# Kernel optimization log

Measured on AMD Instinct MI355X. Metric: run time of the kernel, lower is better.

## Reference

```python
"""Hybrid streaming-encoder residual block (DEPTH layers).

Each layer = [parallel-branch token-mixer sub-layer] + [SwiGLU channel-mixer sub-layer].
Both sub-layers use sandwich RMSNorm (pre and post) and adaLN shift/scale/gate
modulation computed from the per-sequence conditioning vector c.
Token-mixer branches (run on the same normalised, modulated input):
  A) Griffin recurrent branch: causal width-4 depthwise conv -> RG-LRU scan, times GeLU gate branch
  B) multi-scale causal pooling (windows 2/4/8/16 over 4 channel groups, PoolFormer pool-minus-identity)
Each branch is projected to D_MODEL, merged by per-channel sigmoid gates computed from the input,
then one output projection.
Inputs: x (BATCH, SEQ, D_MODEL), c (BATCH, D_MODEL), per-layer parameters with leading DEPTH axis.
Output: (BATCH, SEQ, D_MODEL).
"""
import jax, jax.numpy as jnp
from jax import lax

D_MODEL = 4096
BATCH = 2
SEQ = 8192
DEPTH = 1


RMS_EPS = 1e-6
LRU_WIDTH = D_MODEL
LRU_HEADS = 16
LRU_HEAD_DIM = LRU_WIDTH // LRU_HEADS
CONV_WIDTH = 4
LRU_C = 8.0
POOL_WINDOWS = (2, 4, 8, 16)
POOL_GROUPS = len(POOL_WINDOWS)
POOL_WIDTH = D_MODEL
POOL_GROUP_DIM = POOL_WIDTH // POOL_GROUPS
N_BRANCHES = 2
IN_WIDTH = 2 * LRU_WIDTH + POOL_WIDTH + N_BRANCHES * D_MODEL
D_FF = -(-8 * D_MODEL // (3 * 256)) * 256
N_MOD = 6


def _rmsnorm(x, g):
    x32 = x.astype(jnp.float32)
    y = x32 * lax.rsqrt(jnp.mean(x32 * x32, axis=-1, keepdims=True) + RMS_EPS)
    return y.astype(x.dtype) * g


def _modulate(u, shift, scale):
    return u * (1 + scale[:, None, :]) + shift[:, None, :]


def _causal_depthwise_conv(x, w, b):
    S = x.shape[1]
    xp = jnp.pad(x, ((0, 0), (CONV_WIDTH - 1, 0), (0, 0)))
    y = b
    for k in range(CONV_WIDTH):
        y = y + w[k] * xp[:, k:k + S]
    return y


def _block_diag_linear(x, w, b):
    B, S, _ = x.shape
    xh = x.reshape(B, S, LRU_HEADS, LRU_HEAD_DIM)
    return jnp.einsum('bshi,hij->bshj', xh, w).reshape(B, S, LRU_WIDTH) + b


def _rg_lru(x, w_a, b_a, w_x, b_x, lam):
    B, S, _ = x.shape
    r = jax.nn.sigmoid(_block_diag_linear(x, w_a, b_a).astype(jnp.float32))
    i = jax.nn.sigmoid(_block_diag_linear(x, w_x, b_x).astype(jnp.float32))
    log_a = -LRU_C * r * jax.nn.softplus(-lam.astype(jnp.float32))
    a = jnp.exp(log_a)
    u = jnp.sqrt(-jnp.expm1(2.0 * log_a)) * (i * x.astype(jnp.float32))

    def step(h, inp):
        a_t, u_t = inp
        h = a_t * h + u_t
        return h, h

    h0 = jnp.zeros((B, LRU_WIDTH), jnp.float32)
    _, hs = lax.scan(step, h0, (jnp.swapaxes(a, 0, 1), jnp.swapaxes(u, 0, 1)))
    return jnp.swapaxes(hs, 0, 1).astype(x.dtype)


def _multiscale_pool(p, pool_w, pool_scale):
    B, S, _ = p.shape
    p32 = p.astype(jnp.float32).reshape(B, S, POOL_GROUPS, POOL_GROUP_DIM)
    cs = jnp.cumsum(p32, axis=1)
    t = jnp.arange(S)
    outs = []
    for g, w in enumerate(POOL_WINDOWS):
        csg = cs[:, :, g]
        prev = jnp.pad(csg, ((0, 0), (w, 0), (0, 0)))[:, :S]
        cnt = jnp.minimum(t + 1, w).astype(jnp.float32)[None, :, None]
        outs.append((csg - prev) / cnt)
    pooled = (jnp.stack(outs, axis=2) - p32).astype(p.dtype)
    mixed = jnp.einsum('bsgi,gij->bsgj', pooled, pool_w).reshape(B, S, POOL_WIDTH)
    return mixed * pool_scale


def _normal(k, shape, fan_in):
    return jax.random.normal(k, shape, jnp.float32) * (fan_in ** -0.5)


def setup_inputs(seed: int = 0) -> dict:
    key = jax.random.key(seed)
    ks = jax.random.split(key, 24)
    L = DEPTH
    u = jax.random.uniform(ks[11], (L, LRU_WIDTH), jnp.float32, 0.9, 0.999)
    a0 = u ** (1.0 / LRU_C)
    lru_lambda = jnp.log(a0) - jnp.log1p(-a0)
    return {
        "x": jax.random.normal(ks[0], (BATCH, SEQ, D_MODEL), jnp.float32),
        "c": jax.random.normal(ks[1], (BATCH, D_MODEL), jnp.float32),
        "w_ada": _normal(ks[2], (L, D_MODEL, N_MOD * D_MODEL), D_MODEL),
        "b_ada": 0.02 * jax.random.normal(ks[3], (L, N_MOD * D_MODEL), jnp.float32),
        "g_mix_pre": 1.0 + 0.05 * jax.random.normal(ks[4], (L, D_MODEL), jnp.float32),
        "g_mix_post": 1.0 + 0.05 * jax.random.normal(ks[5], (L, D_MODEL), jnp.float32),
        "w_in": _normal(ks[6], (L, D_MODEL, IN_WIDTH), D_MODEL),
        "conv_w": _normal(ks[7], (L, CONV_WIDTH, LRU_WIDTH), CONV_WIDTH),
        "conv_b": 0.02 * jax.random.normal(ks[8], (L, LRU_WIDTH), jnp.float32),
        "w_rg_a": _normal(ks[9], (L, LRU_HEADS, LRU_HEAD_DIM, LRU_HEAD_DIM), LRU_HEAD_DIM),
        "b_rg_a": 0.02 * jax.random.normal(ks[10], (L, LRU_WIDTH), jnp.float32),
        "w_rg_x": _normal(ks[12], (L, LRU_HEADS, LRU_HEAD_DIM, LRU_HEAD_DIM), LRU_HEAD_DIM),
        "b_rg_x": 0.02 * jax.random.normal(ks[13], (L, LRU_WIDTH), jnp.float32),
        "lru_lambda": lru_lambda,
        "pool_w": _normal(ks[14], (L, POOL_GROUPS, POOL_GROUP_DIM, POOL_GROUP_DIM), POOL_GROUP_DIM),
        "pool_scale": 1.0 + 0.1 * jax.random.normal(ks[15], (L, POOL_WIDTH), jnp.float32),
        "w_branch_lru": _normal(ks[16], (L, LRU_WIDTH, D_MODEL), LRU_WIDTH),
        "w_branch_pool": _normal(ks[17], (L, POOL_WIDTH, D_MODEL), POOL_WIDTH),
        "w_o": _normal(ks[18], (L, D_MODEL, D_MODEL), D_MODEL),
        "g_ffn_pre": 1.0 + 0.05 * jax.random.normal(ks[19], (L, D_MODEL), jnp.float32),
        "g_ffn_post": 1.0 + 0.05 * jax.random.normal(ks[20], (L, D_MODEL), jnp.float32),
        "w_gate_up": _normal(ks[21], (L, D_MODEL, 2 * D_FF), D_MODEL),
        "w_down": _normal(ks[22], (L, D_FF, D_MODEL), D_FF),
    }


def reference(x, c, w_ada, b_ada, g_mix_pre, g_mix_post, w_in, conv_w, conv_b,
              w_rg_a, b_rg_a, w_rg_x, b_rg_x, lru_lambda, pool_w, pool_scale,
              w_branch_lru, w_branch_pool, w_o, g_ffn_pre, g_ffn_post, w_gate_up, w_down):
    splits = [LRU_WIDTH, 2 * LRU_WIDTH, 2 * LRU_WIDTH + POOL_WIDTH,
              2 * LRU_WIDTH + POOL_WIDTH + D_MODEL]
    c_act = jax.nn.silu(c)
    for l in range(DEPTH):
        mod = c_act @ w_ada[l] + b_ada[l]
        sh_m, sc_m, gt_m, sh_f, sc_f, gt_f = jnp.split(mod, N_MOD, axis=-1)

        u = _modulate(_rmsnorm(x, g_mix_pre[l]), sh_m, sc_m)
        proj = u @ w_in[l]
        xr, gr, xp, m_lru, m_pool = jnp.split(proj, splits, axis=-1)
        xr = _causal_depthwise_conv(xr, conv_w[l], conv_b[l])
        y_lru = _rg_lru(xr, w_rg_a[l], b_rg_a[l], w_rg_x[l], b_rg_x[l], lru_lambda[l]) * jax.nn.gelu(gr)
        y_pool = _multiscale_pool(xp, pool_w[l], pool_scale[l])
        merged = (jax.nn.sigmoid(m_lru) * (y_lru @ w_branch_lru[l])
                  + jax.nn.sigmoid(m_pool) * (y_pool @ w_branch_pool[l]))
        y = merged @ w_o[l]
        x = x + gt_m[:, None, :] * _rmsnorm(y, g_mix_post[l])

        u = _modulate(_rmsnorm(x, g_ffn_pre[l]), sh_f, sc_f)
        gate, up = jnp.split(u @ w_gate_up[l], 2, axis=-1)
        y = (jax.nn.silu(gate) * up) @ w_down[l]
        x = x + gt_f[:, None, :] * _rmsnorm(y, g_ffn_post[l])
    return x
```

## Files before the change

kernel.hip:

```cpp
#include <hip/hip_runtime.h>
#include <cstdio>
#include <cstdint>

#ifndef MK_N_LAUNCHES
#define MK_N_LAUNCHES 1
#endif

namespace pg8 {
#define PG8_LAS __attribute__((address_space(3)))
typedef unsigned short bf16_t;
typedef short bf16x8 __attribute__((ext_vector_type(8)));
typedef float f32x4 __attribute__((ext_vector_type(4)));
typedef unsigned u32x4 __attribute__((ext_vector_type(4)));
typedef unsigned u32x2 __attribute__((ext_vector_type(2)));
constexpr int BM = 256, BK = 64, HALF = 128, HTB = HALF * BK * 2  , STAGE_BYTES = 8 * HTB, NXCD = 8, WGM = 8;

__host__ __device__ __forceinline__ int lds_byte(int r, int c) { const int st = (r >> 4) * 2 + (c >> 5), rr = r & 15, cc = c & 31, ob = rr * 64 + cc * 2; return st * 1024 + (ob ^ (((ob >> 9) & 1) << 5)); }
__host__ __device__ __forceinline__ void stage_rc(int b, int& R, int& C) { const int st = b / 1024, sb = b % 1024, swz = sb ^ (((sb >> 9) & 1) << 5); R = (st >> 1) * 16 + swz / 64; C = (st & 1) * 32 + (swz % 64) / 2; }
__host__ __device__ __forceinline__ int perm32(int rho) { const int n = rho >> 4, i = rho & 15; return 8 * (i >> 2) + 4 * n + (i & 3); }

struct Unit { int pm, pn; };
struct Gemm { const bf16_t* A; const bf16_t* Bt; int M, N, K, lda, ldb, agshift; };

struct StaticOrder {
    int nM, nN, nwg, G, c;
    __host__ __device__ void init(int M, int N, int G_, int c_) { nM = M / BM; nN = N / BM; nwg = nM * nN; G = G_; c = c_; }
    __host__ __device__ bool next(int i, Unit& u) const {
        const long L = (long)i * G + c; if (L >= nwg) return false;
        int wgid = (int)L; { const int q = nwg / NXCD, r = nwg % NXCD, xcd = wgid % NXCD, off = wgid / NXCD; wgid = (xcd < r ? xcd * (q + 1) : r * (q + 1) + (xcd - r) * q) + off; }
        const int nig = WGM * nN, gid = wgid / nig, fm = gid * WGM, gsz = (nM - fm) < WGM ? (nM - fm) : WGM;
        u.pm = fm + ((wgid % nig) % gsz); u.pn = (wgid % nig) / gsz; return true;
    }
    __device__ __forceinline__ void a_ready(const Unit&) const {}
    __device__ __forceinline__ void done(const Unit&) const {}
};

__device__ __forceinline__ unsigned cvt_pk_bf16(float lo, float hi) { unsigned r; asm volatile("v_cvt_pk_bf16_f32 %0, %1, %2" : "=v"(r) : "v"(lo), "v"(hi)); return r; }
__device__ __forceinline__ float bf_lo(unsigned w) { return __uint_as_float(w << 16); }
__device__ __forceinline__ float bf_hi(unsigned w) { return __uint_as_float(w & 0xffff0000u); }
__device__ __forceinline__ float fast_rcp(float x) { return __builtin_amdgcn_rcpf(x); }
__device__ __forceinline__ float fast_exp(float x) { return __builtin_amdgcn_exp2f(x * 1.44269504088896f); }
__device__ __forceinline__ float sigmoidf_(float x) { return fast_rcp(1.0f + fast_exp(-x)); }
__device__ __forceinline__ float siluf_(float x) { return x * sigmoidf_(x); }
__device__ __forceinline__ float gelu_tanh_(float x) { const float z = 1.5957691216057308f * (x + 0.044715f * x * x * x); return x * sigmoidf_(z); }

struct EpiPlain {
    static constexpr bool PERM = true;
    bf16_t* O; int ldc;
    __device__ __forceinline__ void operator()(const f32x4 (&acc)[2][2][4][2], const Unit& u, int wr, int wc, int fr, int fq) const {
        const int row0 = u.pm * BM + wr * 64 + fr, col0 = u.pn * BM + wc * 32 + 8 * fq;
#pragma unroll
        for (int ai = 0; ai < 2; ++ai)
#pragma unroll
            for (int m = 0; m < 4; ++m) { bf16_t* rowp = O + (size_t)(row0 + ai * HALF + m * 16) * ldc + col0;
#pragma unroll
                for (int bj = 0; bj < 2; ++bj) { const f32x4 v0 = acc[ai][bj][m][0], v1 = acc[ai][bj][m][1];
                    u32x4 w; w.x = cvt_pk_bf16(v0[0], v0[1]); w.y = cvt_pk_bf16(v0[2], v0[3]); w.z = cvt_pk_bf16(v1[0], v1[1]); w.w = cvt_pk_bf16(v1[2], v1[3]);
                    *(u32x4*)(rowp + bj * HALF) = w; } }
    }
};
struct EpiScale {
    static constexpr bool PERM = true;
    bf16_t* O; int ldc; const float* scale;
    __device__ __forceinline__ void operator()(const f32x4 (&acc)[2][2][4][2], const Unit& u, int wr, int wc, int fr, int fq) const {
        const int row0 = u.pm * BM + wr * 64 + fr, col0 = u.pn * BM + wc * 32 + 8 * fq;
        f32x4 sv[2][2];
#pragma unroll
        for (int bj = 0; bj < 2; ++bj)
#pragma unroll
            for (int n = 0; n < 2; ++n) sv[bj][n] = *(const f32x4*)(scale + col0 + bj * HALF + 4 * n);
#pragma unroll
        for (int ai = 0; ai < 2; ++ai)
#pragma unroll
            for (int m = 0; m < 4; ++m) { bf16_t* rowp = O + (size_t)(row0 + ai * HALF + m * 16) * ldc + col0;
#pragma unroll
                for (int bj = 0; bj < 2; ++bj) { const f32x4 v0 = acc[ai][bj][m][0] * sv[bj][0], v1 = acc[ai][bj][m][1] * sv[bj][1];
                    u32x4 w; w.x = cvt_pk_bf16(v0[0], v0[1]); w.y = cvt_pk_bf16(v0[2], v0[3]); w.z = cvt_pk_bf16(v1[0], v1[1]); w.w = cvt_pk_bf16(v1[2], v1[3]);
                    *(u32x4*)(rowp + bj * HALF) = w; } }
    }
};
template <bool ADD> struct EpiGate {
    static constexpr bool PERM = true;
    bf16_t* O; int ldc; const bf16_t* Gt; int ldg;
    __device__ __forceinline__ void operator()(const f32x4 (&acc)[2][2][4][2], const Unit& u, int wr, int wc, int fr, int fq) const {
        const int row0 = u.pm * BM + wr * 64 + fr, col0 = u.pn * BM + wc * 32 + 8 * fq;
#pragma unroll
        for (int ai = 0; ai < 2; ++ai)
#pragma unroll
            for (int m = 0; m < 4; ++m) { const size_t row = (size_t)(row0 + ai * HALF + m * 16); bf16_t* rowp = O + row * ldc + col0; const bf16_t* gp = Gt + row * ldg + col0;
#pragma unroll
                for (int bj = 0; bj < 2; ++bj) { const u32x4 g = *(const u32x4*)(gp + bj * HALF); const f32x4 v0 = acc[ai][bj][m][0], v1 = acc[ai][bj][m][1];
                    float o[8];
                    o[0] = sigmoidf_(bf_lo(g.x)) * v0[0]; o[1] = sigmoidf_(bf_hi(g.x)) * v0[1]; o[2] = sigmoidf_(bf_lo(g.y)) * v0[2]; o[3] = sigmoidf_(bf_hi(g.y)) * v0[3];
                    o[4] = sigmoidf_(bf_lo(g.z)) * v1[0]; o[5] = sigmoidf_(bf_hi(g.z)) * v1[1]; o[6] = sigmoidf_(bf_lo(g.w)) * v1[2]; o[7] = sigmoidf_(bf_hi(g.w)) * v1[3];
                    if (ADD) { const u32x4 p = *(const u32x4*)(rowp + bj * HALF);
                        o[0] += bf_lo(p.x); o[1] += bf_hi(p.x); o[2] += bf_lo(p.y); o[3] += bf_hi(p.y); o[4] += bf_lo(p.z); o[5] += bf_hi(p.z); o[6] += bf_lo(p.w); o[7] += bf_hi(p.w); }
                    u32x4 w; w.x = cvt_pk_bf16(o[0], o[1]); w.y = cvt_pk_bf16(o[2], o[3]); w.z = cvt_pk_bf16(o[4], o[5]); w.w = cvt_pk_bf16(o[6], o[7]);
                    *(u32x4*)(rowp + bj * HALF) = w; }
                asm volatile("" ::: "memory"); }
    }
};
struct EpiSwiglu {
    static constexpr bool PERM = true;
    bf16_t* O; int ldc;
    __device__ __forceinline__ void operator()(const f32x4 (&acc)[2][2][4][2], const Unit& u, int wr, int wc, int fr, int fq) const {
        const int row0 = u.pm * BM + wr * 64 + fr, col0 = u.pn * HALF + wc * 32 + 8 * fq;
#pragma unroll
        for (int ai = 0; ai < 2; ++ai)
#pragma unroll
            for (int m = 0; m < 4; ++m) { bf16_t* rowp = O + (size_t)(row0 + ai * HALF + m * 16) * ldc + col0;
                const f32x4 g0 = acc[ai][0][m][0], g1 = acc[ai][0][m][1], u0 = acc[ai][1][m][0], u1 = acc[ai][1][m][1];
                u32x4 w; w.x = cvt_pk_bf16(siluf_(g0[0]) * u0[0], siluf_(g0[1]) * u0[1]); w.y = cvt_pk_bf16(siluf_(g0[2]) * u0[2], siluf_(g0[3]) * u0[3]);
                w.z = cvt_pk_bf16(siluf_(g1[0]) * u1[0], siluf_(g1[1]) * u1[1]); w.w = cvt_pk_bf16(siluf_(g1[2]) * u1[2], siluf_(g1[3]) * u1[3]);
                *(u32x4*)rowp = w; }
    }
};
struct EpiRg {
    static constexpr bool PERM = false;
    const bf16_t* XC; unsigned* AU; const float* b_a; const float* b_x; const float* sp8; int ldx;
    __device__ __forceinline__ void operator()(const f32x4 (&acc)[2][2][4][2], const Unit& u, int wr, int wc, int fr, int fq) const {
        const int row0 = u.pm * BM + wr * 64 + fr, chb = u.pn * HALF + wc * 32 + 4 * fq;
#pragma unroll
        for (int n = 0; n < 2; ++n) { const int ch = chb + 16 * n;
            const f32x4 ba = *(const f32x4*)(b_a + ch), bx = *(const f32x4*)(b_x + ch), sp = *(const f32x4*)(sp8 + ch);
#pragma unroll
            for (int ai = 0; ai < 2; ++ai)
#pragma unroll
                for (int m = 0; m < 4; ++m) { const size_t row = (size_t)(row0 + ai * HALF + m * 16);
                    const u32x2 xw = *(const u32x2*)(XC + row * ldx + ch);
                    const float xv[4] = {bf_lo(xw.x), bf_hi(xw.x), bf_lo(xw.y), bf_hi(xw.y)};
                    const f32x4 rp = acc[ai][0][m][n] + ba, ip = acc[ai][1][m][n] + bx;
                    unsigned w[4];
#pragma unroll
                    for (int j = 0; j < 4; ++j) { const float r = sigmoidf_(rp[j]), ig = sigmoidf_(ip[j]); const float la = sp[j] * r, x2 = la + la;
                        const float poly = x2 * (1.0f + x2 * (0.5f + x2 * (0.16666667f + x2 * (0.041666668f + x2 * (0.0083333338f + x2 * 0.0013888889f)))));
                        const float em1 = (x2 > -0.25f) ? poly : (fast_exp(x2) - 1.0f);
                        const float mult = __builtin_sqrtf(fmaxf(-em1, 0.0f));
                        w[j] = cvt_pk_bf16(la, mult * ig * xv[j]); }
                    u32x4 o; o.x = w[0]; o.y = w[1]; o.z = w[2]; o.w = w[3];
                    *(u32x4*)(AU + row * ldx + ch) = o;
                    asm volatile("" ::: "memory"); __builtin_amdgcn_sched_barrier(0); } }
    }
};

template <class Epi, class Sched, bool ALIGN_EPI = false, bool SP2 = false>
__device__ __forceinline__ void gemm_phase(PG8_LAS unsigned char* lds, const Gemm g, const Sched& S, const Epi& E) {
    const int tid = threadIdx.x, wid = __builtin_amdgcn_readfirstlane(tid >> 6), lane = tid & 63, wr = wid >> 2, wc = wid & 3, fr = lane & 15, fq = lane >> 4;
    const int K = g.K, nt = K / BK;
    unsigned voffA[2], voffB[2];
#pragma unroll
    for (int i = 0; i < 2; ++i) { int R, C; stage_rc(tid * 16 + i * 8192, R, C); const int Rb = Epi::PERM ? ((R & ~31) + perm32(R & 31)) : R;
        voffA[i] = (unsigned)(R * g.lda + C) * 2u; voffB[i] = (unsigned)(Rb * g.ldb + C) * 2u; }
    const size_t kstep = (size_t)(BK * 2);
    const size_t hstepA = (size_t)HALF * g.lda * 2, hstepB = (size_t)HALF * g.ldb * 2;
    const size_t tstepA = 2 * hstepA, tstepB = 2 * hstepB;
    const unsigned ldsw = (unsigned)wid * 1024u;
    const int aoff = lds_byte(wr * 64 + fr, fq * 8), boff = lds_byte(wc * 32 + fr, fq * 8);
#define PG8_SA(b, h) (((b) * 2 + (h)) * HTB)
#define PG8_SB(b, h) ((4 + (b) * 2 + (h)) * HTB)
#define PG8_STAGE(bufoff, gbase, voff) do { _Pragma("unroll") for (int _i = 0; _i < 2; ++_i) \
        __builtin_amdgcn_global_load_lds((const unsigned*)((const char*)(gbase) + (voff)[_i]), (PG8_LAS unsigned*)(lds + (bufoff) + ldsw + _i * 8192), 16, 0, 0); } while (0)
#define PG8_LDA(dst, b, h) do { _Pragma("unroll") for (int m = 0; m < 4; ++m) _Pragma("unroll") for (int k = 0; k < 2; ++k) dst[m][k] = *(const PG8_LAS bf16x8*)(lds + PG8_SA(b, h) + aoff + m * 2048 + k * 1024); } while (0)
#define PG8_LDB(dst, b, h) do { _Pragma("unroll") for (int n = 0; n < 2; ++n) _Pragma("unroll") for (int k = 0; k < 2; ++k) dst[n][k] = *(const PG8_LAS bf16x8*)(lds + PG8_SB(b, h) + boff + n * 2048 + k * 1024); } while (0)
#define PG8_MMA(ai, bj, At, Bt) do { __builtin_amdgcn_s_setprio(1); _Pragma("unroll") for (int m = 0; m < 4; ++m) _Pragma("unroll") for (int n = 0; n < 2; ++n) _Pragma("unroll") for (int k = 0; k < 2; ++k) \
        acc[ai][bj][m][n] = __builtin_amdgcn_mfma_f32_16x16x32_bf16(Bt[n][k], At[m][k], acc[ai][bj][m][n], 0, 0, 0); __builtin_amdgcn_s_setprio(0); } while (0)
#define PG8_WAIT_V(n) asm volatile("s_waitcnt vmcnt(" #n ")" ::: "memory")
#define PG8_WAIT_L(n) asm volatile("s_waitcnt lgkmcnt(" #n ")" ::: "memory")
#define PG8_BAR __builtin_amdgcn_s_barrier()
#define PG8_SCHED __builtin_amdgcn_sched_barrier(0)
#define PG8_ABASE(u) ((const char*)g.A + (size_t)(u).pm * tstepA + (size_t)((u).pn >> g.agshift) * (size_t)K * 2)
#define PG8_BBASE(u) ((const char*)g.Bt + (size_t)(u).pn * tstepB)
    Unit cur, nxt; int ui = 0;
    if (!S.next(0, cur)) return;
    f32x4 acc[2][2][4][2];
#pragma unroll
    for (int a = 0; a < 2; ++a)
#pragma unroll
        for (int b = 0; b < 2; ++b)
#pragma unroll
            for (int m = 0; m < 4; ++m)
#pragma unroll
                for (int n = 0; n < 2; ++n) acc[a][b][m][n] = (f32x4){0.f, 0.f, 0.f, 0.f};
    bf16x8 At[4][2], B0[2][2], B1[2][2];
    const char* cA = PG8_ABASE(cur); const char* cB = PG8_BBASE(cur);
    S.a_ready(cur);
    if constexpr (SP2) {
        PG8_STAGE(PG8_SB(0, 0), cB, voffB); PG8_STAGE(PG8_SB(0, 1), cB + hstepB, voffB); PG8_STAGE(PG8_SA(0, 0), cA, voffA); PG8_STAGE(PG8_SA(0, 1), cA + hstepA, voffA);
        if (wr == 1) PG8_BAR;
        PG8_WAIT_V(2); PG8_BAR;
        PG8_STAGE(PG8_SB(1, 0), cB + kstep, voffB); PG8_STAGE(PG8_SA(1, 0), cA + kstep, voffA); PG8_STAGE(PG8_SB(1, 1), cB + hstepB + kstep, voffB);
        PG8_WAIT_V(6); PG8_BAR;
    } else {
        PG8_STAGE(PG8_SB(0, 0), cB, voffB); PG8_STAGE(PG8_SA(0, 0), cA, voffA); PG8_STAGE(PG8_SB(0, 1), cB + hstepB, voffB); PG8_STAGE(PG8_SA(0, 1), cA + hstepA, voffA);
        if (wr == 1) PG8_BAR;
        PG8_WAIT_V(4); PG8_BAR;
        PG8_STAGE(PG8_SB(1, 0), cB + kstep, voffB); PG8_STAGE(PG8_SA(1, 0), cA + kstep, voffA); PG8_STAGE(PG8_SB(1, 1), cB + hstepB + kstep, voffB);
        PG8_WAIT_V(6); PG8_BAR;
    }
    for (;;) {
        const bool has_next = S.next(ui + 1, nxt);
        const char* nA = has_next ? PG8_ABASE(nxt) : cA; const char* nB = has_next ? PG8_BBASE(nxt) : cB;
#pragma unroll 1
        for (int t = 0; t < nt; t += 2) {
            const bool last = (t == nt - 2);
            const char* a1 = cA + (size_t)(t + 1) * kstep;
            const char* a2 = last ? nA : cA + (size_t)(t + 2) * kstep; const char* b2 = last ? nB : cB + (size_t)(t + 2) * kstep;
            const char* a3 = a2 + kstep; const char* b3 = b2 + kstep;
            if (last && has_next) S.a_ready(nxt);
            if constexpr (SP2) {
            PG8_LDB(B0, 0, 0); PG8_LDB(B1, 0, 1); PG8_SCHED; PG8_LDA(At, 0, 0); PG8_STAGE(PG8_SA(1, 1), a1 + hstepA, voffA);
            PG8_WAIT_V(8); PG8_WAIT_L(0); PG8_BAR; PG8_MMA(0, 0, At, B0); PG8_MMA(0, 1, At, B1); PG8_BAR; PG8_SCHED;
            PG8_LDA(At, 0, 1); PG8_STAGE(PG8_SB(0, 0), b2, voffB); PG8_STAGE(PG8_SB(0, 1), b2 + hstepB, voffB); PG8_STAGE(PG8_SA(0, 0), a2, voffA);
            PG8_WAIT_V(8); PG8_WAIT_L(0); PG8_BAR; PG8_MMA(1, 0, At, B0); PG8_MMA(1, 1, At, B1); PG8_BAR; PG8_SCHED;
            PG8_LDB(B0, 1, 0); PG8_LDB(B1, 1, 1); PG8_SCHED; PG8_LDA(At, 1, 0); PG8_STAGE(PG8_SA(0, 1), a2 + hstepA, voffA);
            PG8_WAIT_V(8); PG8_WAIT_L(0); PG8_BAR; PG8_MMA(0, 0, At, B0); PG8_MMA(0, 1, At, B1); PG8_BAR; PG8_SCHED;
            PG8_LDA(At, 1, 1); PG8_STAGE(PG8_SB(1, 0), b3, voffB); PG8_STAGE(PG8_SB(1, 1), b3 + hstepB, voffB); PG8_STAGE(PG8_SA(1, 0), a3, voffA);
            PG8_WAIT_V(8); PG8_WAIT_L(0); PG8_BAR; PG8_MMA(1, 0, At, B0); PG8_MMA(1, 1, At, B1); PG8_BAR; PG8_SCHED;
            } else {
            PG8_LDB(B0, 0, 0); PG8_SCHED; PG8_LDA(At, 0, 0); PG8_STAGE(PG8_SA(1, 1), a1 + hstepA, voffA);
            PG8_WAIT_L(8); PG8_BAR; PG8_WAIT_L(0); PG8_MMA(0, 0, At, B0); PG8_BAR; PG8_SCHED;
            PG8_LDB(B1, 0, 1); PG8_STAGE(PG8_SB(0, 0), b2, voffB);
            PG8_BAR; PG8_WAIT_L(0); PG8_MMA(0, 1, At, B1); PG8_BAR;
            PG8_LDA(At, 0, 1); PG8_STAGE(PG8_SA(0, 0), a2, voffA);
            PG8_BAR; PG8_WAIT_L(0); PG8_MMA(1, 0, At, B0); PG8_BAR; PG8_SCHED;
            PG8_STAGE(PG8_SB(0, 1), b2 + hstepB, voffB);
            PG8_WAIT_V(6); PG8_BAR; PG8_MMA(1, 1, At, B1); PG8_BAR;
            PG8_LDB(B0, 1, 0); PG8_SCHED; PG8_LDA(At, 1, 0); PG8_STAGE(PG8_SA(0, 1), a2 + hstepA, voffA);
            PG8_WAIT_L(8); PG8_BAR; PG8_WAIT_L(0); PG8_MMA(0, 0, At, B0); PG8_BAR; PG8_SCHED;
            PG8_LDB(B1, 1, 1); PG8_STAGE(PG8_SB(1, 0), b3, voffB);
            PG8_BAR; PG8_WAIT_L(0); PG8_MMA(0, 1, At, B1); PG8_BAR;
            PG8_LDA(At, 1, 1); PG8_STAGE(PG8_SA(1, 0), a3, voffA);
            PG8_BAR; PG8_WAIT_L(0); PG8_MMA(1, 0, At, B0); PG8_BAR; PG8_SCHED;
            PG8_STAGE(PG8_SB(1, 1), b3 + hstepB, voffB);
            PG8_WAIT_V(6); PG8_BAR; PG8_MMA(1, 1, At, B1); PG8_BAR;
            }
        }
        if constexpr (ALIGN_EPI) { if (wr == 0) PG8_BAR; }
        E(acc, cur, wr, wc, fr, fq); S.done(cur);
        if (!has_next) break;
#pragma unroll
        for (int a = 0; a < 2; ++a)
#pragma unroll
            for (int b = 0; b < 2; ++b)
#pragma unroll
                for (int m = 0; m < 4; ++m)
#pragma unroll
                    for (int n = 0; n < 2; ++n) acc[a][b][m][n] = (f32x4){0.f, 0.f, 0.f, 0.f};
        cur = nxt; cA = nA; cB = nB; ++ui;
        if constexpr (ALIGN_EPI) { if (wr == 1) PG8_BAR; }
    }
    PG8_WAIT_V(0);
    if constexpr (!ALIGN_EPI) { if (wr == 0) PG8_BAR; }
    PG8_BAR;
#undef PG8_SA
#undef PG8_SB
#undef PG8_STAGE
#undef PG8_LDA
#undef PG8_LDB
#undef PG8_MMA
#undef PG8_WAIT_V
#undef PG8_WAIT_L
#undef PG8_BAR
#undef PG8_SCHED
#undef PG8_ABASE
#undef PG8_BBASE
}
}

constexpr int NWAVES = 8;
constexpr int N_LAUNCHES = MK_N_LAUNCHES;
constexpr int NPH = 13;
constexpr int BATCH = 2, SEQ = 8192, D = 4096, M = BATCH * SEQ;
constexpr int NIN = 5 * D;
constexpr int DFF = 11008, NGU = 2 * DFF;
constexpr int NMOD = 6 * D;
constexpr int HEADS = 16, HD = 256, PGRP = 4, PGD = 1024;
constexpr float RMS_EPS = 1e-6f;
constexpr int SCAN_T = 256, SCAN_NC = SEQ / SCAN_T;

constexpr size_t MiB = 1u << 20;
constexpr size_t WS_CTL = 0, CTL_ZERO_BYTES = 1 * MiB;
constexpr size_t WS_MOD = 1 * MiB;
constexpr size_t WS_SP8 = WS_MOD + 256 * 1024;
constexpr size_t WS_CP = WS_MOD + 512 * 1024;
constexpr size_t WS_WRG = 2 * MiB;
constexpr size_t WS_WPOOL = 6 * MiB;
constexpr size_t WS_WBL = 14 * MiB;
constexpr size_t WS_WBP = 46 * MiB;
constexpr size_t WS_WO = 78 * MiB;
constexpr size_t WS_WIN = 110 * MiB;
constexpr size_t WS_XC = 110 * MiB;
constexpr size_t WS_MERGED = 110 * MiB;
constexpr size_t WS_SCANC = 240 * MiB;
constexpr size_t WS_U = 270 * MiB;
constexpr size_t WS_POOLED = 270 * MiB;
constexpr size_t WS_PROJ = 398 * MiB;
constexpr size_t WS_WGU = 398 * MiB;
constexpr size_t WS_WDN = 570 * MiB;
constexpr size_t WS_H = 656 * MiB;
constexpr size_t WS_AU = 1038 * MiB;
constexpr size_t WS_Y = 1038 * MiB;
constexpr size_t WS_Y2 = 1166 * MiB;
constexpr size_t WS_YL = 1294 * MiB;
constexpr size_t WS_YP = 1422 * MiB;
constexpr size_t WS_END = 1550 * MiB;
static_assert(WS_WIN + (size_t)NIN * D * 2 <= WS_U && WS_SCANC + 2 * MiB <= WS_U && WS_XC + (size_t)M * D * 2 <= WS_SCANC, "ws map 1");
static_assert(WS_U + (size_t)M * D * 2 <= WS_PROJ && WS_PROJ + (size_t)M * NIN * 2 <= WS_AU, "ws map 2");
static_assert(WS_WGU + (size_t)NGU * D * 2 <= WS_WDN && WS_WDN + (size_t)D * DFF * 2 <= WS_H && WS_H + (size_t)M * DFF * 2 <= WS_AU, "ws map 3");
static_assert(WS_AU + (size_t)M * D * 4 <= WS_YL && WS_Y2 + (size_t)M * D * 2 <= WS_YL && WS_YP + (size_t)M * D * 2 <= WS_END, "ws map 4");
constexpr int CW_TMO = 0;
constexpr int CW_BAR = 4096;

constexpr int RING_OFF = 0, RING_BYTES = 131072;
constexpr int LDSCTL_OFF = RING_BYTES, MISC_OFF = LDSCTL_OFF + 320;
constexpr int LDS_BYTES = 147456;
static_assert(MISC_OFF + 128 <= LDS_BYTES, "LDS map");

#define GAS __attribute__((address_space(1)))
#define LAS __attribute__((address_space(3)))
typedef unsigned short bf16;
typedef unsigned v4u __attribute__((ext_vector_type(4)));
typedef unsigned v2u __attribute__((ext_vector_type(2)));
typedef float f32x4 __attribute__((ext_vector_type(4)));
typedef float f32x2 __attribute__((ext_vector_type(2)));
typedef GAS unsigned gu32;
#define RLX_AGENT __ATOMIC_RELAXED, __HIP_MEMORY_SCOPE_AGENT
#define LDS_WAIT() asm volatile("s_waitcnt lgkmcnt(0)" ::: "memory")
#define VM_WAIT() asm volatile("s_waitcnt vmcnt(0)" ::: "memory")
using pg8::cvt_pk_bf16; using pg8::bf_lo; using pg8::bf_hi;

#define XB_TMO      128
#define XB_XCNT(j)  (256  + 64 * (j))
#define XB_XSUB(j)  (1280 + 64 * (j))
#define XB_XGEN(j)  (2304 + 64 * (j))
#define XB_TOP      3328
#define XB_TOPGEN   3392
#define XCD_BAR_WORDS 3456
#define XB_SPIN_CAP (1u << 18)

__device__ __forceinline__ unsigned xb_ld(unsigned* p)              { return __hip_atomic_load(p, __ATOMIC_RELAXED, __HIP_MEMORY_SCOPE_AGENT); }
__device__ __forceinline__ unsigned xb_add(unsigned* p, unsigned v) { return __hip_atomic_fetch_add(p, v, __ATOMIC_RELAXED, __HIP_MEMORY_SCOPE_AGENT); }
__device__ __forceinline__ unsigned xb_xcc_id() { return (unsigned)__builtin_amdgcn_s_getreg((3 << 11) | 20) & 0xFu; }
#define XB_SPIN(cond, bar) do { unsigned _sp = 0; while (cond) { __builtin_amdgcn_s_sleep(1); \
    if ((++_sp & 255u) == 0u) { if (xb_ld(&(bar)[XB_TMO])) break; if (_sp > XB_SPIN_CAP) { atomicAdd(&(bar)[XB_TMO], 1u); break; } } } } while (0)

struct XcdBarrier {
    unsigned* bar; unsigned x;
    volatile LAS unsigned* st;
};
__device__ __forceinline__ XcdBarrier xcd_barrier_post(unsigned* bar, volatile LAS unsigned* st) {
    XcdBarrier b; b.bar = bar; b.x = xb_xcc_id(); b.st = st;
    if (threadIdx.x == 0) (void)xb_add(&bar[XB_XCNT(b.x)], 1u);
    return b;
}
__device__ __forceinline__ void xcd_barrier_complete(unsigned* bar, unsigned x, unsigned& nloc, unsigned& nx) {
    const unsigned G = gridDim.x * gridDim.y * gridDim.z;
    unsigned sum, cnt, mine, sp = 0u;
    for (;;) {
        sum = 0u; cnt = 0u; mine = 0u;
#pragma unroll
        for (unsigned j = 0; j < 16; ++j) { const unsigned c = xb_ld(&bar[XB_XCNT(j)]); sum += c; cnt += (c > 0u) ? 1u : 0u; mine = (j == x) ? c : mine; }
        if (sum == G) break;
        __builtin_amdgcn_s_sleep(1);
        if ((++sp & 255u) == 0u) { if (xb_ld(&bar[XB_TMO])) break; if (sp > XB_SPIN_CAP) { atomicAdd(&bar[XB_TMO], 1u); break; } }
    }
    nloc = mine > 0u ? mine : 1u; nx = cnt > 0u ? cnt : 1u;
}
__device__ __forceinline__ void xcd_barrier(const XcdBarrier& b) {
    asm volatile("s_waitcnt vmcnt(0)" ::: "memory");
    __syncthreads();
    if (threadIdx.x == 0) {
        unsigned* bar = b.bar;
        __builtin_amdgcn_s_waitcnt(0);
        unsigned nloc = b.st[0], nx = b.st[1];
        if (nloc == 0u) { xcd_barrier_complete(bar, b.x, nloc, nx); b.st[0] = nloc; b.st[1] = nx; }
        const unsigned old = xb_add(&bar[XB_XSUB(b.x)], 1u);
        const unsigned gen = old / nloc;
        if (old + 1u == (gen + 1u) * nloc) {
            __builtin_amdgcn_fence(__ATOMIC_RELEASE, "agent");
            asm volatile("s_waitcnt vmcnt(0)" ::: "memory");
            const unsigned og = xb_add(&bar[XB_TOP], 1u);
            const unsigned tg = og / nx;
            if (og + 1u == (tg + 1u) * nx) xb_add(&bar[XB_TOPGEN], 1u);
            else XB_SPIN(xb_ld(&bar[XB_TOPGEN]) == tg, bar);
            __builtin_amdgcn_fence(__ATOMIC_ACQUIRE, "agent");
            xb_add(&bar[XB_XGEN(b.x)], 1u);
            asm volatile("s_waitcnt vmcnt(0)" ::: "memory");
        } else {
            XB_SPIN(xb_ld(&bar[XB_XGEN(b.x)]) == gen, bar);
            __builtin_amdgcn_fence(__ATOMIC_ACQUIRE, "agent");
            asm volatile("s_waitcnt vmcnt(0)" ::: "memory");
        }
    }
    __syncthreads();
}

__device__ __forceinline__ float wave_sum(float v) {
#pragma unroll
    for (int o = 1; o < 64; o <<= 1) v += __shfl_xor(v, o);
    return v;
}
__device__ __forceinline__ float dot4(f32x4 a) { return (a.x * a.x + a.y * a.y) + (a.z * a.z + a.w * a.w); }

__device__ __forceinline__ void transpose_item(const float* W, int N, bf16* WT, int ldk, int k0, int n0, int drow0, LAS float* scr, int lane) {
#pragma unroll 8
    for (int i = 0; i < 32; ++i) { const int kk = 2 * i + (lane >> 5); scr[kk * 33 + (lane & 31)] = W[(size_t)(k0 + kk) * N + n0 + (lane & 31)]; }
    LDS_WAIT(); asm volatile("" ::: "memory");
    const int c = lane & 7;
#pragma unroll
    for (int j = 0; j < 4; ++j) { const int n = (lane >> 3) + 8 * j; const LAS float* s = scr + (8 * c) * 33 + n;
        v4u o; o.x = cvt_pk_bf16(s[0 * 33], s[1 * 33]); o.y = cvt_pk_bf16(s[2 * 33], s[3 * 33]); o.z = cvt_pk_bf16(s[4 * 33], s[5 * 33]); o.w = cvt_pk_bf16(s[6 * 33], s[7 * 33]);
        *(v4u*)(WT + (size_t)(drow0 + n) * ldk + k0 + 8 * c) = o; }
    LDS_WAIT(); asm volatile("" ::: "memory");
}
template <int DMAP>
__device__ __forceinline__ void transpose_matrix(const float* W, int K, int N, bf16* WT, int ldk, int drow_off, LAS float* scr, int lane, int gw, int NGW, int& itbase) {
    const int nblk = N / 32, nitems = (K / 64) * nblk;
    int it = gw - (itbase % NGW); if (it < 0) it += NGW;
    for (; it < nitems; it += NGW) {
        const int kb = it / nblk, nb = it % nblk, n0 = 32 * nb;
        int drow;
        if (DMAP == 1) { const int isup = n0 >= DFF ? 1 : 0, j = n0 - isup * DFF; drow = (j >> 7) * 256 + isup * 128 + (j & 127); }
        else drow = n0;
        transpose_item(W, N, WT, ldk, 64 * kb, n0, drow_off + drow, scr, lane);
    }
    itbase += nitems;
}

struct Args { const float* in[23]; float* out; unsigned char* ws; int ph_lo, ph_hi, li, pad; };

__global__ void __launch_bounds__(NWAVES * 64, 2) fwd_kernel(Args args) {
    extern __shared__ __attribute__((aligned(16))) unsigned char lds_raw[];
    LAS unsigned char* lds = (LAS unsigned char*)lds_raw;
    volatile LAS unsigned* MISC = (volatile LAS unsigned*)(lds + MISC_OFF);
    const int tid = threadIdx.x, lane = tid & 63, wave = __builtin_amdgcn_readfirstlane(tid >> 6);
    const int G = gridDim.x; const int bx = blockIdx.x; const int vcu = (G % 8 == 0) ? (bx % 8) * (G / 8) + bx / 8 : bx;
    unsigned char* ws = args.ws;
    gu32* ctl = (gu32*)(ws + WS_CTL);
    const float* x = args.in[0]; const float* cvec = args.in[1]; const float* w_ada = args.in[2]; const float* b_ada = args.in[3];
    const float* g_mix_pre = args.in[4]; const float* g_mix_post = args.in[5]; const float* w_in = args.in[6]; const float* conv_w = args.in[7]; const float* conv_b = args.in[8];
    const float* w_rg_a = args.in[9]; const float* b_rg_a = args.in[10]; const float* w_rg_x = args.in[11]; const float* b_rg_x = args.in[12]; const float* lam = args.in[13];
    const float* pool_w = args.in[14]; const float* pool_scale = args.in[15]; const float* w_bl = args.in[16]; const float* w_bp = args.in[17]; const float* w_o = args.in[18];
    const float* g_ffn_pre = args.in[19]; const float* g_ffn_post = args.in[20]; const float* w_gu = args.in[21]; const float* w_dn = args.in[22];
    float* out = args.out;
    float* mod = (float*)(ws + WS_MOD); float* sp8 = (float*)(ws + WS_SP8);
    bf16* Wrg_t = (bf16*)(ws + WS_WRG); bf16* Wpool_t = (bf16*)(ws + WS_WPOOL); bf16* Wbl_t = (bf16*)(ws + WS_WBL); bf16* Wbp_t = (bf16*)(ws + WS_WBP); bf16* Wo_t = (bf16*)(ws + WS_WO);
    bf16* Win_t = (bf16*)(ws + WS_WIN); bf16* Wgu_t = (bf16*)(ws + WS_WGU); bf16* Wdn_t = (bf16*)(ws + WS_WDN);
    bf16* U = (bf16*)(ws + WS_U); bf16* PROJ = (bf16*)(ws + WS_PROJ); bf16* XC = (bf16*)(ws + WS_XC); bf16* POOLED = (bf16*)(ws + WS_POOLED);
    unsigned* AU = (unsigned*)(ws + WS_AU); float* SCP = (float*)(ws + WS_SCANC); float* SCH = SCP + BATCH * SCAN_NC * D;
    bf16* YL = (bf16*)(ws + WS_YL); bf16* YP = (bf16*)(ws + WS_YP); bf16* MERGED = (bf16*)(ws + WS_MERGED); bf16* Y = (bf16*)(ws + WS_Y); bf16* Y2 = (bf16*)(ws + WS_Y2); bf16* H = (bf16*)(ws + WS_H);

    for (int u = tid; u < (LDS_BYTES - LDSCTL_OFF) / 4; u += NWAVES * 64) ((LAS unsigned*)(lds + LDSCTL_OFF))[u] = 0u;
    __syncthreads();
    XcdBarrier bar; bar.bar = (unsigned*)(ctl + CW_BAR) + args.li * XCD_BAR_WORDS; bar.x = 0; bar.st = nullptr;
    if (N_LAUNCHES != NPH) bar = xcd_barrier_post((unsigned*)(ctl + CW_BAR) + args.li * XCD_BAR_WORDS, MISC + 8);
#define GRID_BAR() do { if (N_LAUNCHES != NPH) xcd_barrier(bar); } while (0)
    const int lo = args.ph_lo, hi = args.ph_hi;
#ifndef PH_MASK
#define PH_MASK 0x1fff
#endif
#define IN(k) (((PH_MASK >> (k)) & 1) && lo <= (k) && (k) < hi)
#define BOTH(k) (IN(k) && IN((k) + 1))
    const int gw = vcu * NWAVES + wave, NGW = G * NWAVES;

    if (IN(0)) {
        {
            LAS float* cact = (LAS float*)lds; LAS float* red = (LAS float*)(lds + 32768);
            for (int i = tid; i < BATCH * D; i += NWAVES * 64) { const float v = cvec[i]; cact[i] = pg8::siluf_(v); }
            __syncthreads();
            const int cg = tid % 24, kg = tid / 24;
            for (int g = vcu; g < NMOD / 96; g += G) {
                if (kg < 21) {
                    f32x4 a0 = {0.f, 0.f, 0.f, 0.f}, a1 = {0.f, 0.f, 0.f, 0.f};
                    const float* wp = w_ada + (size_t)g * 96 + cg * 4;
#pragma unroll 8
                    for (int k = kg; k < D; k += 21) { const f32x4 w = *(const f32x4*)(wp + (size_t)k * NMOD); const float c0 = cact[k], c1 = cact[D + k]; a0 += w * c0; a1 += w * c1; }
                    LAS float* rp = red + (kg * 24 + cg) * 8;
                    rp[0] = a0.x; rp[1] = a0.y; rp[2] = a0.z; rp[3] = a0.w; rp[4] = a1.x; rp[5] = a1.y; rp[6] = a1.z; rp[7] = a1.w;
                }
                __syncthreads();
                if (tid < 192) { const int cgo = tid >> 3, r = tid & 7, b = r >> 2, j = r & 3; float s = 0.f;
#pragma unroll
                    for (int q = 0; q < 21; ++q) s += red[(q * 24 + cgo) * 8 + r];
                    const int n = g * 96 + cgo * 4 + j; mod[b * NMOD + n] = s + b_ada[n]; }
                __syncthreads();
            }
        }
        for (int i = bx * NWAVES * 64 + tid; i < D; i += G * NWAVES * 64) { const float l = lam[i]; sp8[i] = -8.0f * log1pf(expf(-l)); }
        {
            LAS float* scr = (LAS float*)(lds + wave * 16384);
            int itbase = 0;
            transpose_matrix<0>(w_in, D, NIN, Win_t, D, 0, scr, lane, gw, NGW, itbase);
            for (int h = 0; h < HEADS; ++h) {
                const int nblk = HD / 32, nitems = (HD / 64) * nblk * 2;
                int it = gw - (itbase % NGW); if (it < 0) it += NGW;
                for (; it < nitems; it += NGW) { const int which = it / ((HD / 64) * nblk), r = it % ((HD / 64) * nblk), kb = r / nblk, nb = r % nblk, n0 = 32 * nb;
                    const float* W = (which ? w_rg_x : w_rg_a) + (size_t)h * HD * HD;
                    transpose_item(W, HD, Wrg_t, HD, 64 * kb, n0, h * 512 + (n0 >> 7) * 256 + which * 128 + (n0 & 127), scr, lane); }
                itbase += nitems;
            }
            for (int gi = 0; gi < PGRP; ++gi) transpose_matrix<0>(pool_w + (size_t)gi * PGD * PGD, PGD, PGD, Wpool_t, PGD, gi * PGD, scr, lane, gw, NGW, itbase);
            transpose_matrix<0>(w_bl, D, D, Wbl_t, D, 0, scr, lane, gw, NGW, itbase);
            transpose_matrix<0>(w_bp, D, D, Wbp_t, D, 0, scr, lane, gw, NGW, itbase);
            transpose_matrix<0>(w_o, D, D, Wo_t, D, 0, scr, lane, gw, NGW, itbase);
        }
        if (BOTH(0)) GRID_BAR();
    }

    if (IN(1)) {
        LAS float* cA = (LAS float*)lds; LAS float* cB = cA + D;
        int cur_b = -1;
        for (int chunk = vcu; chunk < M / 64; chunk += G) {
            const int b = chunk / (SEQ / 64);
            if (b != cur_b) { __syncthreads();
                for (int i = tid; i < D; i += NWAVES * 64) { cA[i] = g_mix_pre[i] * (1.0f + mod[b * NMOD + 1 * D + i]); cB[i] = mod[b * NMOD + 0 * D + i]; }
                __syncthreads(); cur_b = b; }
            for (int r = wave; r < 64; r += NWAVES) { const size_t row = (size_t)chunk * 64 + r;
                const f32x4* xr = (const f32x4*)(x + row * D) + lane;
                f32x4 v[16]; float s = 0.f;
#pragma unroll
                for (int j = 0; j < 16; ++j) { v[j] = xr[64 * j]; s += dot4(v[j]); }
                const float rstd = 1.0f / sqrtf(wave_sum(s) * (1.0f / D) + RMS_EPS);
                v2u* o8 = (v2u*)(U + row * D) + lane;
#pragma unroll
                for (int j = 0; j < 16; ++j) { const f32x4 a = ((const LAS f32x4*)cA)[lane + 64 * j], bb = ((const LAS f32x4*)cB)[lane + 64 * j]; const f32x4 o = v[j] * rstd * a + bb;
                    v2u w; w.x = cvt_pk_bf16(o.x, o.y); w.y = cvt_pk_bf16(o.z, o.w); o8[64 * j] = w; }
            }
        }
        if (BOTH(1)) GRID_BAR();
    }

    if (IN(2)) {
        pg8::Gemm g{U, Win_t, M, NIN, D, D, D, 30}; pg8::StaticOrder S; S.init(M, NIN, G, bx);
        pg8::EpiPlain E{PROJ, NIN};
        pg8::gemm_phase<pg8::EpiPlain, pg8::StaticOrder, true, true>(lds + RING_OFF, g, S, E);
        if (BOTH(2)) GRID_BAR();
    }

    if (IN(3)) {
        const int ch0 = tid * 8;
        float cw[4][8], cb[8];
#pragma unroll
        for (int k = 0; k < 4; ++k) { const f32x4 a = *(const f32x4*)(conv_w + k * D + ch0), b = *(const f32x4*)(conv_w + k * D + ch0 + 4);
            cw[k][0] = a.x; cw[k][1] = a.y; cw[k][2] = a.z; cw[k][3] = a.w; cw[k][4] = b.x; cw[k][5] = b.y; cw[k][6] = b.z; cw[k][7] = b.w; }
        { const f32x4 a = *(const f32x4*)(conv_b + ch0), b = *(const f32x4*)(conv_b + ch0 + 4); cb[0] = a.x; cb[1] = a.y; cb[2] = a.z; cb[3] = a.w; cb[4] = b.x; cb[5] = b.y; cb[6] = b.z; cb[7] = b.w; }
        const int pw = 2 << (tid >> 7);
        for (int chunk = vcu; chunk < M / 64; chunk += G) {
#pragma unroll 2
            for (int r = 0; r < 64; ++r) { const size_t m = (size_t)chunk * 64 + r; const int t = (int)(m % SEQ);
                const bf16* pr = PROJ + m * NIN + ch0;
                float a[8];
#pragma unroll
                for (int j = 0; j < 8; ++j) a[j] = cb[j];
#pragma unroll
                for (int k = 0; k < 4; ++k) { if (t - 3 + k >= 0) { const v4u q = *(const v4u*)(pr - (ptrdiff_t)(3 - k) * NIN);
                    a[0] += cw[k][0] * bf_lo(q.x); a[1] += cw[k][1] * bf_hi(q.x); a[2] += cw[k][2] * bf_lo(q.y); a[3] += cw[k][3] * bf_hi(q.y);
                    a[4] += cw[k][4] * bf_lo(q.z); a[5] += cw[k][5] * bf_hi(q.z); a[6] += cw[k][6] * bf_lo(q.w); a[7] += cw[k][7] * bf_hi(q.w); } }
                { v4u o; o.x = cvt_pk_bf16(a[0], a[1]); o.y = cvt_pk_bf16(a[2], a[3]); o.z = cvt_pk_bf16(a[4], a[5]); o.w = cvt_pk_bf16(a[6], a[7]); *(v4u*)(XC + m * D + ch0) = o; }
                const bf16* pp = pr + 2 * D;
                const int cnt = (t + 1 < pw) ? (t + 1) : pw;
                float s[8], p0[8];
#pragma unroll
                for (int j = 0; j < 8; ++j) s[j] = 0.f;
#pragma unroll
                for (int q = 0; q < 16; ++q) { if (q < cnt) { const v4u w = *(const v4u*)(pp - (ptrdiff_t)q * NIN);
                    const float f[8] = {bf_lo(w.x), bf_hi(w.x), bf_lo(w.y), bf_hi(w.y), bf_lo(w.z), bf_hi(w.z), bf_lo(w.w), bf_hi(w.w)};
#pragma unroll
                    for (int j = 0; j < 8; ++j) { s[j] += f[j]; if (q == 0) p0[j] = f[j]; } } }
                const float inv = 1.0f / (float)cnt;
                { v4u o; o.x = cvt_pk_bf16(s[0] * inv - p0[0], s[1] * inv - p0[1]); o.y = cvt_pk_bf16(s[2] * inv - p0[2], s[3] * inv - p0[3]);
                  o.z = cvt_pk_bf16(s[4] * inv - p0[4], s[5] * inv - p0[5]); o.w = cvt_pk_bf16(s[6] * inv - p0[6], s[7] * inv - p0[7]); *(v4u*)(POOLED + m * D + ch0) = o; }
            }
        }
        if (BOTH(3)) GRID_BAR();
    }

    if (IN(4)) {
#ifndef P4_NO_RG
        { pg8::Gemm g{XC, Wrg_t, M, HEADS * 512, HD, D, HD, 1}; pg8::StaticOrder S; S.init(M, HEADS * 512, G, bx);
          pg8::EpiRg E{XC, AU, b_rg_a, b_rg_x, sp8, D};
          pg8::gemm_phase<pg8::EpiRg, pg8::StaticOrder, true, true>(lds + RING_OFF, g, S, E); }
#endif
#ifndef P4_NO_POOL
        { pg8::Gemm g{POOLED, Wpool_t, M, D, PGD, D, PGD, 2}; pg8::StaticOrder S; S.init(M, D, G, bx);
          pg8::EpiScale E{YP, D, pool_scale};
          pg8::gemm_phase<pg8::EpiScale, pg8::StaticOrder, true, true>(lds + RING_OFF, g, S, E); }
#endif
        if (BOTH(4)) GRID_BAR();
    }

    if (IN(5)) {
        for (int id = gw; id < BATCH * SCAN_NC * 32; id += NGW) { const int cgp = id & 31, chunk = (id >> 5) % SCAN_NC, b = id / (32 * SCAN_NC);
            const int ch = cgp * 128 + lane * 2; const size_t row0 = (size_t)b * SEQ + (size_t)chunk * SCAN_T;
            const v2u* p = (const v2u*)(AU + row0 * D + ch);
            float S0 = 0.f, S1 = 0.f, h0 = 0.f, h1 = 0.f;
#pragma unroll 16
            for (int r = 0; r < SCAN_T; ++r) { const v2u w = p[(size_t)r * (D / 2)];
                const float l0 = bf_lo(w.x), u0 = bf_hi(w.x), l1 = bf_lo(w.y), u1 = bf_hi(w.y);
                h0 = pg8::fast_exp(l0) * h0 + u0; h1 = pg8::fast_exp(l1) * h1 + u1; S0 += l0; S1 += l1; }
            const size_t o = ((size_t)(b * SCAN_NC + chunk)) * D + ch;
            *(f32x2*)(SCP + o) = (f32x2){pg8::fast_exp(S0), pg8::fast_exp(S1)}; *(f32x2*)(SCH + o) = (f32x2){h0, h1};
        }
        if (BOTH(5)) GRID_BAR();
    }

    if (IN(6)) {
        for (int id = gw; id < BATCH * SCAN_NC * 32; id += NGW) { const int cgp = id & 31, chunk = (id >> 5) % SCAN_NC, b = id / (32 * SCAN_NC);
            const int ch = cgp * 128 + lane * 2; const size_t row0 = (size_t)b * SEQ + (size_t)chunk * SCAN_T;
            float h0 = 0.f, h1 = 0.f;
            for (int c = 0; c < chunk; ++c) { const size_t o = ((size_t)(b * SCAN_NC + c)) * D + ch; const f32x2 P = *(const f32x2*)(SCP + o), Hh = *(const f32x2*)(SCH + o);
                h0 = P.x * h0 + Hh.x; h1 = P.y * h1 + Hh.y; }
            const v2u* p = (const v2u*)(AU + row0 * D + ch); const unsigned* gp = (const unsigned*)(PROJ + row0 * NIN + D + ch); unsigned* yo = (unsigned*)(YL + row0 * D + ch);
#pragma unroll 16
            for (int r = 0; r < SCAN_T; ++r) { const v2u w = p[(size_t)r * (D / 2)]; const unsigned gq = gp[(size_t)r * (NIN / 2)];
                const float l0 = bf_lo(w.x), u0 = bf_hi(w.x), l1 = bf_lo(w.y), u1 = bf_hi(w.y);
                h0 = pg8::fast_exp(l0) * h0 + u0; h1 = pg8::fast_exp(l1) * h1 + u1;
                yo[(size_t)r * (D / 2)] = cvt_pk_bf16(h0 * pg8::gelu_tanh_(bf_lo(gq)), h1 * pg8::gelu_tanh_(bf_hi(gq))); }
        }
        if (BOTH(6)) GRID_BAR();
    }

    if (IN(7)) {
        { pg8::Gemm g{YL, Wbl_t, M, D, D, D, D, 30}; pg8::StaticOrder S; S.init(M, D, G, bx);
          pg8::EpiGate<false> E{MERGED, D, PROJ + 3 * D, NIN};
          pg8::gemm_phase<pg8::EpiGate<false>, pg8::StaticOrder, true, true>(lds + RING_OFF, g, S, E); }
        { pg8::Gemm g{YP, Wbp_t, M, D, D, D, D, 30}; pg8::StaticOrder S; S.init(M, D, G, bx);
          pg8::EpiGate<true> E{MERGED, D, PROJ + 4 * D, NIN};
          pg8::gemm_phase<pg8::EpiGate<true>, pg8::StaticOrder, true, true>(lds + RING_OFF, g, S, E); }
        if (BOTH(7)) GRID_BAR();
    }

    if (IN(8)) {
        pg8::Gemm g{MERGED, Wo_t, M, D, D, D, D, 30}; pg8::StaticOrder S; S.init(M, D, G, bx);
        pg8::EpiPlain E{Y, D};
        pg8::gemm_phase<pg8::EpiPlain, pg8::StaticOrder, true, true>(lds + RING_OFF, g, S, E);
        if (BOTH(8)) GRID_BAR();
    }

    if (IN(9)) {
        {
            LAS float* cG = (LAS float*)lds; LAS float* cA = cG + D; LAS float* cB = cA + D;
            int cur_b = -1;
            for (int chunk = vcu; chunk < M / 64; chunk += G) {
                const int b = chunk / (SEQ / 64);
                if (b != cur_b) { __syncthreads();
                    for (int i = tid; i < D; i += NWAVES * 64) { cG[i] = mod[b * NMOD + 2 * D + i] * g_mix_post[i]; cA[i] = g_ffn_pre[i] * (1.0f + mod[b * NMOD + 4 * D + i]); cB[i] = mod[b * NMOD + 3 * D + i]; }
                    __syncthreads(); cur_b = b; }
                for (int r = wave; r < 64; r += NWAVES) { const size_t row = (size_t)chunk * 64 + r;
                    const f32x4* xr = (const f32x4*)(x + row * D) + lane; const v2u* yr = (const v2u*)(Y + row * D) + lane;
                    f32x4 v[16]; v2u yv[16]; float sy = 0.f;
#pragma unroll
                    for (int j = 0; j < 16; ++j) { v[j] = xr[64 * j]; yv[j] = yr[64 * j]; }
#pragma unroll
                    for (int j = 0; j < 16; ++j) { const f32x4 y = {bf_lo(yv[j].x), bf_hi(yv[j].x), bf_lo(yv[j].y), bf_hi(yv[j].y)}; sy += dot4(y); }
                    const float rstdy = 1.0f / sqrtf(wave_sum(sy) * (1.0f / D) + RMS_EPS);
                    float s1 = 0.f; f32x4* orow = (f32x4*)(out + row * D) + lane;
#pragma unroll
                    for (int j = 0; j < 16; ++j) { const f32x4 y = {bf_lo(yv[j].x), bf_hi(yv[j].x), bf_lo(yv[j].y), bf_hi(yv[j].y)}; const f32x4 gq = ((const LAS f32x4*)cG)[lane + 64 * j];
                        v[j] = v[j] + gq * (y * rstdy); s1 += dot4(v[j]); orow[64 * j] = v[j]; }
                    const float rstd1 = 1.0f / sqrtf(wave_sum(s1) * (1.0f / D) + RMS_EPS);
                    v2u* o8 = (v2u*)(U + row * D) + lane;
#pragma unroll
                    for (int j = 0; j < 16; ++j) { const f32x4 a = ((const LAS f32x4*)cA)[lane + 64 * j], bb = ((const LAS f32x4*)cB)[lane + 64 * j]; const f32x4 o = v[j] * rstd1 * a + bb;
                        v2u w; w.x = cvt_pk_bf16(o.x, o.y); w.y = cvt_pk_bf16(o.z, o.w); o8[64 * j] = w; }
                }
            }
        }
        __syncthreads();
        {
            LAS float* scr = (LAS float*)(lds + wave * 16384);
            int itbase = 0;
            transpose_matrix<1>(w_gu, D, NGU, Wgu_t, D, 0, scr, lane, gw, NGW, itbase);
            transpose_matrix<0>(w_dn, DFF, D, Wdn_t, DFF, 0, scr, lane, gw, NGW, itbase);
        }
        if (BOTH(9)) GRID_BAR();
    }

    if (IN(10)) {
        pg8::Gemm g{U, Wgu_t, M, NGU, D, D, D, 30}; pg8::StaticOrder S; S.init(M, NGU, G, bx);
        pg8::EpiSwiglu E{H, DFF};
        pg8::gemm_phase<pg8::EpiSwiglu, pg8::StaticOrder, true, true>(lds + RING_OFF, g, S, E);
        if (BOTH(10)) GRID_BAR();
    }

    if (IN(11)) {
        pg8::Gemm g{H, Wdn_t, M, D, DFF, DFF, DFF, 30}; pg8::StaticOrder S; S.init(M, D, G, bx);
        pg8::EpiPlain E{Y2, D};
        pg8::gemm_phase<pg8::EpiPlain, pg8::StaticOrder, true, true>(lds + RING_OFF, g, S, E);
        if (BOTH(11)) GRID_BAR();
    }

    if (IN(12)) {
        LAS float* cG = (LAS float*)lds;
        int cur_b = -1;
        for (int chunk = vcu; chunk < M / 64; chunk += G) {
            const int b = chunk / (SEQ / 64);
            if (b != cur_b) { __syncthreads();
                for (int i = tid; i < D; i += NWAVES * 64) cG[i] = mod[b * NMOD + 5 * D + i] * g_ffn_post[i];
                __syncthreads(); cur_b = b; }
            for (int r = wave; r < 64; r += NWAVES) { const size_t row = (size_t)chunk * 64 + r;
                f32x4* xr = (f32x4*)(out + row * D) + lane; const v2u* yr = (const v2u*)(Y2 + row * D) + lane;
                f32x4 v[16]; v2u yv[16]; float sy = 0.f;
#pragma unroll
                for (int j = 0; j < 16; ++j) { v[j] = xr[64 * j]; yv[j] = yr[64 * j]; }
#pragma unroll
                for (int j = 0; j < 16; ++j) { const f32x4 y = {bf_lo(yv[j].x), bf_hi(yv[j].x), bf_lo(yv[j].y), bf_hi(yv[j].y)}; sy += dot4(y); }
                const float rstdy = 1.0f / sqrtf(wave_sum(sy) * (1.0f / D) + RMS_EPS);
#pragma unroll
                for (int j = 0; j < 16; ++j) { const f32x4 y = {bf_lo(yv[j].x), bf_hi(yv[j].x), bf_lo(yv[j].y), bf_hi(yv[j].y)}; const f32x4 gq = ((const LAS f32x4*)cG)[lane + 64 * j];
                    xr[64 * j] = v[j] + gq * (y * rstdy); }
            }
        }
    }
#undef IN
#undef BOTH
#undef GRID_BAR
}

extern "C" void kernel_launch(void* const* d_in, const int* in_sizes, int n_in, void* d_out, int out_size, void* d_ws, size_t ws_size, hipStream_t stream) {
    static int grid = 0;
    if (grid == 0) {
        if (n_in != 23 || in_sizes[0] != M * D || out_size != M * D || ws_size < WS_END) {
            fprintf(stderr, "kernel_launch: built for 23 inputs, x/out of %d floats, >= %zu bytes of workspace; got n_in %d, in0 %d, out %d, ws %zu; nothing launched\n", M * D, (size_t)WS_END, n_in, n_in > 0 ? in_sizes[0] : -1, out_size, ws_size);
            grid = -1; return; }
        int dev = 0, cus = 0, per_cu = 0;
        if (hipGetDevice(&dev) != hipSuccess || hipDeviceGetAttribute(&cus, hipDeviceAttributeMultiprocessorCount, dev) != hipSuccess) { fprintf(stderr, "kernel_launch: device query failed\n"); grid = -1; return; }
        if (hipFuncSetAttribute((const void*)fwd_kernel, hipFuncAttributeMaxDynamicSharedMemorySize, LDS_BYTES) != hipSuccess) { fprintf(stderr, "kernel_launch: hipFuncSetAttribute failed\n"); grid = -1; return; }
        if (hipOccupancyMaxActiveBlocksPerMultiprocessor(&per_cu, (const void*)fwd_kernel, NWAVES * 64, LDS_BYTES) != hipSuccess || per_cu < 1)
            fprintf(stderr, "kernel_launch: note: occupancy query reports %d workgroups per CU\n", per_cu);
        (void)hipGetLastError();
        grid = cus;
    }
    if (grid < 0) return;
    if (hipMemsetAsync((char*)d_ws + WS_CTL, 0, CTL_ZERO_BYTES, stream) != hipSuccess) { fprintf(stderr, "kernel_launch: memset failed\n"); return; }
    Args a{};
    for (int i = 0; i < 23; ++i) a.in[i] = (const float*)d_in[i];
    a.out = (float*)d_out; a.ws = (unsigned char*)d_ws; a.pad = 0;
    for (int li = 0; li < N_LAUNCHES; ++li) {
        a.ph_lo = (N_LAUNCHES == NPH) ? li : (li * NPH) / N_LAUNCHES; a.ph_hi = (N_LAUNCHES == NPH) ? li + 1 : ((li + 1) * NPH) / N_LAUNCHES; a.li = li;
        hipLaunchKernelGGL(fwd_kernel, dim3(grid), dim3(NWAVES * 64), LDS_BYTES, stream, a);
        const hipError_t le = hipPeekAtLastError();
        if (le != hipSuccess) { fprintf(stderr, "kernel_launch: launch %d failed: %s\n", li, hipGetErrorName(le)); break; }
    }
}
```

Baseline: 8.352 ms.

## Rewrite conv/pool with sliding windows, halve scan chunk, store residual in bf16

The conv+pool phase is rewritten so each wave walks a 64-row chunk and carries running conv taps and a sliding pool sum, replacing the per-row reload of up to 16 past rows. The scan chunk length is halved, and the scan is vectorised to four channels per lane. The intermediate residual after the mixer sub-layer is now kept in a bf16 buffer instead of an fp32 write to out, which cuts traffic but lowers the precision of the residual stream. Debug scaffolding is also added (phase duplication macros, a fixed-order GEMM probe, an optional fake-int8 quantisation path), all disabled by default.

```diff
diff --git a/kernel.hip b/kernel.hip
--- a/kernel.hip
+++ b/kernel.hip
@@ -35,6 +35,9 @@
     __device__ __forceinline__ void done(const Unit&) const {}
 };
 
+struct FixedOrder : StaticOrder {
+    __host__ __device__ bool next(int i, Unit& u) const { const bool ok = StaticOrder::next(i, u); u.pm = 0; u.pn = 0; return ok; }
+};
 __device__ __forceinline__ unsigned cvt_pk_bf16(float lo, float hi) { unsigned r; asm volatile("v_cvt_pk_bf16_f32 %0, %1, %2" : "=v"(r) : "v"(lo), "v"(hi)); return r; }
 __device__ __forceinline__ float bf_lo(unsigned w) { return __uint_as_float(w << 16); }
 __device__ __forceinline__ float bf_hi(unsigned w) { return __uint_as_float(w & 0xffff0000u); }
@@ -276,7 +279,7 @@
 constexpr int NMOD = 6 * D;
 constexpr int HEADS = 16, HD = 256, PGRP = 4, PGD = 1024;
 constexpr float RMS_EPS = 1e-6f;
-constexpr int SCAN_T = 256, SCAN_NC = SEQ / SCAN_T;
+constexpr int SCAN_T = 128, SCAN_NC = SEQ / SCAN_T;
 
 constexpr size_t MiB = 1u << 20;
 constexpr size_t WS_CTL = 0, CTL_ZERO_BYTES = 1 * MiB;
@@ -302,9 +305,10 @@
 constexpr size_t WS_Y = 1038 * MiB;
 constexpr size_t WS_Y2 = 1166 * MiB;
 constexpr size_t WS_YL = 1294 * MiB;
+constexpr size_t WS_X1B = 1294 * MiB;
 constexpr size_t WS_YP = 1422 * MiB;
 constexpr size_t WS_END = 1550 * MiB;
-static_assert(WS_WIN + (size_t)NIN * D * 2 <= WS_U && WS_SCANC + 2 * MiB <= WS_U && WS_XC + (size_t)M * D * 2 <= WS_SCANC, "ws map 1");
+static_assert(WS_WIN + (size_t)NIN * D * 2 <= WS_U && WS_SCANC + 4 * MiB <= WS_U && WS_XC + (size_t)M * D * 2 <= WS_SCANC, "ws map 1");
 static_assert(WS_U + (size_t)M * D * 2 <= WS_PROJ && WS_PROJ + (size_t)M * NIN * 2 <= WS_AU, "ws map 2");
 static_assert(WS_WGU + (size_t)NGU * D * 2 <= WS_WDN && WS_WDN + (size_t)D * DFF * 2 <= WS_H && WS_H + (size_t)M * DFF * 2 <= WS_AU, "ws map 3");
 static_assert(WS_AU + (size_t)M * D * 4 <= WS_YL && WS_Y2 + (size_t)M * D * 2 <= WS_YL && WS_YP + (size_t)M * D * 2 <= WS_END, "ws map 4");
@@ -402,19 +406,27 @@
 }
 __device__ __forceinline__ float dot4(f32x4 a) { return (a.x * a.x + a.y * a.y) + (a.z * a.z + a.w * a.w); }
 
-__device__ __forceinline__ void transpose_item(const float* W, int N, bf16* WT, int ldk, int k0, int n0, int drow0, LAS float* scr, int lane) {
+#ifndef FAKEQ
+#define FAKEQ 0
+#endif
+__device__ __forceinline__ float fq8(float v, float inv, float sc) { float q = __builtin_rintf(v * inv); q = fminf(fmaxf(q, -127.f), 127.f); return q * sc; }
+__device__ __forceinline__ void transpose_item(const float* W, int N, bf16* WT, int ldk, int k0, int n0, int drow0, LAS float* scr, int lane, const unsigned* cmax = nullptr) {
 #pragma unroll 8
     for (int i = 0; i < 32; ++i) { const int kk = 2 * i + (lane >> 5); scr[kk * 33 + (lane & 31)] = W[(size_t)(k0 + kk) * N + n0 + (lane & 31)]; }
     LDS_WAIT(); asm volatile("" ::: "memory");
     const int c = lane & 7;
 #pragma unroll
     for (int j = 0; j < 4; ++j) { const int n = (lane >> 3) + 8 * j; const LAS float* s = scr + (8 * c) * 33 + n;
-        v4u o; o.x = cvt_pk_bf16(s[0 * 33], s[1 * 33]); o.y = cvt_pk_bf16(s[2 * 33], s[3 * 33]); o.z = cvt_pk_bf16(s[4 * 33], s[5 * 33]); o.w = cvt_pk_bf16(s[6 * 33], s[7 * 33]);
+        v4u o;
+        if (cmax) { const float am = fmaxf(__uint_as_float(cmax[n0 + n]), 1e-30f), sc = am * (1.0f / 127.0f), inv = 127.0f / am;
+            o.x = cvt_pk_bf16(fq8(s[0 * 33], inv, sc), fq8(s[1 * 33], inv, sc)); o.y = cvt_pk_bf16(fq8(s[2 * 33], inv, sc), fq8(s[3 * 33], inv, sc));
+            o.z = cvt_pk_bf16(fq8(s[4 * 33], inv, sc), fq8(s[5 * 33], inv, sc)); o.w = cvt_pk_bf16(fq8(s[6 * 33], inv, sc), fq8(s[7 * 33], inv, sc)); }
+        else { o.x = cvt_pk_bf16(s[0 * 33], s[1 * 33]); o.y = cvt_pk_bf16(s[2 * 33], s[3 * 33]); o.z = cvt_pk_bf16(s[4 * 33], s[5 * 33]); o.w = cvt_pk_bf16(s[6 * 33], s[7 * 33]); }
         *(v4u*)(WT + (size_t)(drow0 + n) * ldk + k0 + 8 * c) = o; }
     LDS_WAIT(); asm volatile("" ::: "memory");
 }
 template <int DMAP>
-__device__ __forceinline__ void transpose_matrix(const float* W, int K, int N, bf16* WT, int ldk, int drow_off, LAS float* scr, int lane, int gw, int NGW, int& itbase) {
+__device__ __forceinline__ void transpose_matrix(const float* W, int K, int N, bf16* WT, int ldk, int drow_off, LAS float* scr, int lane, int gw, int NGW, int& itbase, const unsigned* cmax = nullptr) {
     const int nblk = N / 32, nitems = (K / 64) * nblk;
     int it = gw - (itbase % NGW); if (it < 0) it += NGW;
     for (; it < nitems; it += NGW) {
@@ -422,9 +434,70 @@
         int drow;
         if (DMAP == 1) { const int isup = n0 >= DFF ? 1 : 0, j = n0 - isup * DFF; drow = (j >> 7) * 256 + isup * 128 + (j & 127); }
         else drow = n0;
-        transpose_item(W, N, WT, ldk, 64 * kb, n0, drow_off + drow, scr, lane);
+        transpose_item(W, N, WT, ldk, 64 * kb, n0, drow_off + drow, scr, lane, cmax);
     }
     itbase += nitems;
+}
+
+__device__ __forceinline__ void col_amax(const float* W, int K, int N, unsigned* cmax, int gtid, int gthreads) {
+    const int ng = N / 4, nks = K / 256;
+    for (int it = gtid; it < ng * nks; it += gthreads) { const int cgp = it % ng, ks = it / ng;
+        const float* p = W + (size_t)ks * 256 * N + cgp * 4; f32x4 m = {0.f, 0.f, 0.f, 0.f};
+#pragma unroll 8
+        for (int k = 0; k < 256; ++k) { const f32x4 w = *(const f32x4*)(p + (size_t)k * N); m.x = fmaxf(m.x, fabsf(w.x)); m.y = fmaxf(m.y, fabsf(w.y)); m.z = fmaxf(m.z, fabsf(w.z)); m.w = fmaxf(m.w, fabsf(w.w)); }
+        atomicMax(cmax + cgp * 4 + 0, __float_as_uint(m.x)); atomicMax(cmax + cgp * 4 + 1, __float_as_uint(m.y)); atomicMax(cmax + cgp * 4 + 2, __float_as_uint(m.z)); atomicMax(cmax + cgp * 4 + 3, __float_as_uint(m.w)); }
+}
+__device__ __forceinline__ void unpack4(const v2u q, float (&f)[4]) { f[0] = bf_lo(q.x); f[1] = bf_hi(q.x); f[2] = bf_lo(q.y); f[3] = bf_hi(q.y); }
+template <int W>
+__device__ __forceinline__ void conv_pool_chunk(const bf16* PROJ, bf16* XC, bf16* POOLED, const float* conv_w, const float* conv_b, int chunk, int ch0) {
+    float cw[4][4], cb[4];
+#pragma unroll
+    for (int k = 0; k < 4; ++k) { const f32x4 a = *(const f32x4*)(conv_w + k * D + ch0); cw[k][0] = a.x; cw[k][1] = a.y; cw[k][2] = a.z; cw[k][3] = a.w; }
+    { const f32x4 a = *(const f32x4*)(conv_b + ch0); cb[0] = a.x; cb[1] = a.y; cb[2] = a.z; cb[3] = a.w; }
+    const size_t row0 = (size_t)chunk * 64; const int t0 = (int)(row0 % SEQ);
+    const bf16* pr = PROJ + row0 * NIN + ch0;
+    float cx[4][4];
+    v2u ph[W];
+    float s[4];
+#pragma unroll
+    for (int j = 0; j < 4; ++j) s[j] = 0.f;
+#pragma unroll
+    for (int q = 0; q < 4; ++q)
+#pragma unroll
+        for (int j = 0; j < 4; ++j) cx[q][j] = 0.f;
+#pragma unroll
+    for (int q = 0; q < W; ++q) ph[q] = (v2u){0u, 0u};
+    if (t0 > 0) {
+#pragma unroll
+        for (int q = 1; q <= 3; ++q) { const v2u x = *(const v2u*)(pr - (ptrdiff_t)q * NIN); unpack4(x, cx[(64 - q) & 3]); }
+#pragma unroll
+        for (int q = 1; q < W; ++q) { const v2u x = *(const v2u*)(pr + 2 * D - (ptrdiff_t)q * NIN); ph[(64 - q) & (W - 1)] = x; float f[4]; unpack4(x, f);
+#pragma unroll
+            for (int j = 0; j < 4; ++j) s[j] += f[j]; }
+    }
+    const bf16* p = pr; bf16* xo = XC + row0 * D + ch0; bf16* po = POOLED + row0 * D + ch0;
+#pragma unroll 1
+    for (int rb = 0; rb < 4; ++rb) {
+#pragma unroll
+        for (int rr = 0; rr < 16; ++rr) { const int r = rb * 16 + rr;
+            const v2u xn = *(const v2u*)p; const v2u pn = *(const v2u*)(p + 2 * D);
+            float xf[4]; unpack4(xn, xf);
+            float a[4];
+#pragma unroll
+            for (int j = 0; j < 4; ++j) a[j] = cb[j] + cw[0][j] * cx[(rr + 1) & 3][j] + cw[1][j] * cx[(rr + 2) & 3][j] + cw[2][j] * cx[(rr + 3) & 3][j] + cw[3][j] * xf[j];
+#pragma unroll
+            for (int j = 0; j < 4; ++j) cx[rr & 3][j] = xf[j];
+            { v2u o; o.x = cvt_pk_bf16(a[0], a[1]); o.y = cvt_pk_bf16(a[2], a[3]); *(v2u*)xo = o; }
+            float pf[4], of[4]; unpack4(pn, pf); unpack4(ph[rr & (W - 1)], of);
+            ph[rr & (W - 1)] = pn;
+            const int t = t0 + r; const int cnt = (t + 1 < W) ? (t + 1) : W; const float inv = 1.0f / (float)cnt;
+#pragma unroll
+            for (int j = 0; j < 4; ++j) { s[j] += pf[j] - of[j]; a[j] = s[j] * inv - pf[j]; }
+            { v2u o; o.x = cvt_pk_bf16(a[0], a[1]); o.y = cvt_pk_bf16(a[2], a[3]); *(v2u*)po = o; }
+            p += NIN; xo += D; po += D;
+            if ((rr & 7) == 7) asm volatile("" ::: "memory");
+        }
+    }
 }
 
 struct Args { const float* in[23]; float* out; unsigned char* ws; int ph_lo, ph_hi, li, pad; };
@@ -448,7 +521,7 @@
     bf16* Win_t = (bf16*)(ws + WS_WIN); bf16* Wgu_t = (bf16*)(ws + WS_WGU); bf16* Wdn_t = (bf16*)(ws + WS_WDN);
     bf16* U = (bf16*)(ws + WS_U); bf16* PROJ = (bf16*)(ws + WS_PROJ); bf16* XC = (bf16*)(ws + WS_XC); bf16* POOLED = (bf16*)(ws + WS_POOLED);
     unsigned* AU = (unsigned*)(ws + WS_AU); float* SCP = (float*)(ws + WS_SCANC); float* SCH = SCP + BATCH * SCAN_NC * D;
-    bf16* YL = (bf16*)(ws + WS_YL); bf16* YP = (bf16*)(ws + WS_YP); bf16* MERGED = (bf16*)(ws + WS_MERGED); bf16* Y = (bf16*)(ws + WS_Y); bf16* Y2 = (bf16*)(ws + WS_Y2); bf16* H = (bf16*)(ws + WS_H);
+    bf16* YL = (bf16*)(ws + WS_YL); bf16* YP = (bf16*)(ws + WS_YP); bf16* MERGED = (bf16*)(ws + WS_MERGED); bf16* Y = (bf16*)(ws + WS_Y); bf16* Y2 = (bf16*)(ws + WS_Y2); bf16* H = (bf16*)(ws + WS_H); bf16* X1B = (bf16*)(ws + WS_X1B);
 
     for (int u = tid; u < (LDS_BYTES - LDSCTL_OFF) / 4; u += NWAVES * 64) ((LAS unsigned*)(lds + LDSCTL_OFF))[u] = 0u;
     __syncthreads();
@@ -460,10 +533,20 @@
 #define PH_MASK 0x1fff
 #endif
 #define IN(k) (((PH_MASK >> (k)) & 1) && lo <= (k) && (k) < hi)
+#ifndef DUP_MASK
+#define DUP_MASK 0
+
+#endif
+#define DUP(k) ((DUP_MASK >> (k)) & 1)
+#define REP(k) _Pragma("unroll 1") for (int rep_ = 0; rep_ < DUP(k) + 1; ++rep_)
 #define BOTH(k) (IN(k) && IN((k) + 1))
     const int gw = vcu * NWAVES + wave, NGW = G * NWAVES;
-
-    if (IN(0)) {
+    unsigned* cmax_in = (unsigned*)(ws + 512 * 1024); unsigned* cmax_gu = (unsigned*)(ws + 640 * 1024);
+
+    if (IN(0)) REP(0) {
+#if FAKEQ
+        col_amax(w_in, D, NIN, cmax_in, bx * NWAVES * 64 + tid, G * NWAVES * 64); col_amax(w_gu, D, NGU, cmax_gu, bx * NWAVES * 64 + tid, G * NWAVES * 64);
+#endif
         {
             LAS float* cact = (LAS float*)lds; LAS float* red = (LAS float*)(lds + 32768);
             for (int i = tid; i < BATCH * D; i += NWAVES * 64) { const float v = cvec[i]; cact[i] = pg8::siluf_(v); }
@@ -490,7 +573,9 @@
         {
             LAS float* scr = (LAS float*)(lds + wave * 16384);
             int itbase = 0;
+#if !FAKEQ
             transpose_matrix<0>(w_in, D, NIN, Win_t, D, 0, scr, lane, gw, NGW, itbase);
+#endif
             for (int h = 0; h < HEADS; ++h) {
                 const int nblk = HD / 32, nitems = (HD / 64) * nblk * 2;
                 int it = gw - (itbase % NGW); if (it < 0) it += NGW;
@@ -507,7 +592,11 @@
         if (BOTH(0)) GRID_BAR();
     }
 
-    if (IN(1)) {
+    if (IN(1)) REP(1) {
+#if FAKEQ
+        { LAS float* scr = (LAS float*)(lds + wave * 16384); int itbase = 0; transpose_matrix<0>(w_in, D, NIN, Win_t, D, 0, scr, lane, gw, NGW, itbase, cmax_in); }
+        __syncthreads();
+#endif
         LAS float* cA = (LAS float*)lds; LAS float* cB = cA + D;
         int cur_b = -1;
         for (int chunk = vcu; chunk < M / 64; chunk += G) {
@@ -522,122 +611,117 @@
                 for (int j = 0; j < 16; ++j) { v[j] = xr[64 * j]; s += dot4(v[j]); }
                 const float rstd = 1.0f / sqrtf(wave_sum(s) * (1.0f / D) + RMS_EPS);
                 v2u* o8 = (v2u*)(U + row * D) + lane;
+#if FAKEQ
+                float am = 0.f;
+#pragma unroll
+                for (int j = 0; j < 16; ++j) { const f32x4 a = ((const LAS f32x4*)cA)[lane + 64 * j], bb = ((const LAS f32x4*)cB)[lane + 64 * j]; v[j] = v[j] * rstd * a + bb;
+                    am = fmaxf(fmaxf(am, fmaxf(fabsf(v[j].x), fabsf(v[j].y))), fmaxf(fabsf(v[j].z), fabsf(v[j].w))); }
+#pragma unroll
+                for (int o = 1; o < 64; o <<= 1) am = fmaxf(am, __shfl_xor(am, o));
+                am = fmaxf(am, 1e-30f); const float qs = am * (1.0f / 127.0f), qi = 127.0f / am;
+#pragma unroll
+                for (int j = 0; j < 16; ++j) { v2u w; w.x = cvt_pk_bf16(fq8(v[j].x, qi, qs), fq8(v[j].y, qi, qs)); w.y = cvt_pk_bf16(fq8(v[j].z, qi, qs), fq8(v[j].w, qi, qs)); o8[64 * j] = w; }
+#else
 #pragma unroll
                 for (int j = 0; j < 16; ++j) { const f32x4 a = ((const LAS f32x4*)cA)[lane + 64 * j], bb = ((const LAS f32x4*)cB)[lane + 64 * j]; const f32x4 o = v[j] * rstd * a + bb;
                     v2u w; w.x = cvt_pk_bf16(o.x, o.y); w.y = cvt_pk_bf16(o.z, o.w); o8[64 * j] = w; }
+#endif
             }
         }
         if (BOTH(1)) GRID_BAR();
     }
 
     if (IN(2)) {
-        pg8::Gemm g{U, Win_t, M, NIN, D, D, D, 30}; pg8::StaticOrder S; S.init(M, NIN, G, bx);
-        pg8::EpiPlain E{PROJ, NIN};
-        pg8::gemm_phase<pg8::EpiPlain, pg8::StaticOrder, true, true>(lds + RING_OFF, g, S, E);
+#define P2_BODY do { pg8::Gemm g{U, Win_t, M, NIN, D, D, D, 30}; pg8::StaticOrder S; S.init(M, NIN, G, bx); \
+        pg8::EpiPlain E{PROJ, NIN}; \
+        pg8::gemm_phase<pg8::EpiPlain, pg8::StaticOrder, true, true>(lds + RING_OFF, g, S, E); } while (0)
+        P2_BODY; if (DUP(2)) { P2_BODY; }
+#ifdef PROBE_FIXED
+        { pg8::Gemm g{U, Win_t, M, NIN, D, D, D, 30}; pg8::FixedOrder S; S.init(M, NIN, G, bx);
+          pg8::EpiPlain E{(bf16*)(ws + WS_AU), NIN};
+          pg8::gemm_phase<pg8::EpiPlain, pg8::FixedOrder, true, true>(lds + RING_OFF, g, S, E); }
+#endif
         if (BOTH(2)) GRID_BAR();
     }
 
-    if (IN(3)) {
-        const int ch0 = tid * 8;
-        float cw[4][8], cb[8];
-#pragma unroll
-        for (int k = 0; k < 4; ++k) { const f32x4 a = *(const f32x4*)(conv_w + k * D + ch0), b = *(const f32x4*)(conv_w + k * D + ch0 + 4);
-            cw[k][0] = a.x; cw[k][1] = a.y; cw[k][2] = a.z; cw[k][3] = a.w; cw[k][4] = b.x; cw[k][5] = b.y; cw[k][6] = b.z; cw[k][7] = b.w; }
-        { const f32x4 a = *(const f32x4*)(conv_b + ch0), b = *(const f32x4*)(conv_b + ch0 + 4); cb[0] = a.x; cb[1] = a.y; cb[2] = a.z; cb[3] = a.w; cb[4] = b.x; cb[5] = b.y; cb[6] = b.z; cb[7] = b.w; }
-        const int pw = 2 << (tid >> 7);
-        for (int chunk = vcu; chunk < M / 64; chunk += G) {
-#pragma unroll 2
-            for (int r = 0; r < 64; ++r) { const size_t m = (size_t)chunk * 64 + r; const int t = (int)(m % SEQ);
-                const bf16* pr = PROJ + m * NIN + ch0;
-                float a[8];
-#pragma unroll
-                for (int j = 0; j < 8; ++j) a[j] = cb[j];
-#pragma unroll
-                for (int k = 0; k < 4; ++k) { if (t - 3 + k >= 0) { const v4u q = *(const v4u*)(pr - (ptrdiff_t)(3 - k) * NIN);
-                    a[0] += cw[k][0] * bf_lo(q.x); a[1] += cw[k][1] * bf_hi(q.x); a[2] += cw[k][2] * bf_lo(q.y); a[3] += cw[k][3] * bf_hi(q.y);
-                    a[4] += cw[k][4] * bf_lo(q.z); a[5] += cw[k][5] * bf_hi(q.z); a[6] += cw[k][6] * bf_lo(q.w); a[7] += cw[k][7] * bf_hi(q.w); } }
-                { v4u o; o.x = cvt_pk_bf16(a[0], a[1]); o.y = cvt_pk_bf16(a[2], a[3]); o.z = cvt_pk_bf16(a[4], a[5]); o.w = cvt_pk_bf16(a[6], a[7]); *(v4u*)(XC + m * D + ch0) = o; }
-                const bf16* pp = pr + 2 * D;
-                const int cnt = (t + 1 < pw) ? (t + 1) : pw;
-                float s[8], p0[8];
-#pragma unroll
-                for (int j = 0; j < 8; ++j) s[j] = 0.f;
-#pragma unroll
-                for (int q = 0; q < 16; ++q) { if (q < cnt) { const v4u w = *(const v4u*)(pp - (ptrdiff_t)q * NIN);
-                    const float f[8] = {bf_lo(w.x), bf_hi(w.x), bf_lo(w.y), bf_hi(w.y), bf_lo(w.z), bf_hi(w.z), bf_lo(w.w), bf_hi(w.w)};
-#pragma unroll
-                    for (int j = 0; j < 8; ++j) { s[j] += f[j]; if (q == 0) p0[j] = f[j]; } } }
-                const float inv = 1.0f / (float)cnt;
-                { v4u o; o.x = cvt_pk_bf16(s[0] * inv - p0[0], s[1] * inv - p0[1]); o.y = cvt_pk_bf16(s[2] * inv - p0[2], s[3] * inv - p0[3]);
-                  o.z = cvt_pk_bf16(s[4] * inv - p0[4], s[5] * inv - p0[5]); o.w = cvt_pk_bf16(s[6] * inv - p0[6], s[7] * inv - p0[7]); *(v4u*)(POOLED + m * D + ch0) = o; }
+    if (IN(3)) REP(3) {
+        for (int id = gw; id < (M / 64) * 16; id += NGW) { const int chunk = id >> 4, cgp = id & 15, ch0 = cgp * 256 + lane * 4;
+            switch (cgp >> 2) {
+                case 0: conv_pool_chunk<2>(PROJ, XC, POOLED, conv_w, conv_b, chunk, ch0); break;
+                case 1: conv_pool_chunk<4>(PROJ, XC, POOLED, conv_w, conv_b, chunk, ch0); break;
+                case 2: conv_pool_chunk<8>(PROJ, XC, POOLED, conv_w, conv_b, chunk, ch0); break;
+                default: conv_pool_chunk<16>(PROJ, XC, POOLED, conv_w, conv_b, chunk, ch0); break;
             }
         }
         if (BOTH(3)) GRID_BAR();
     }
 
     if (IN(4)) {
-#ifndef P4_NO_RG
-        { pg8::Gemm g{XC, Wrg_t, M, HEADS * 512, HD, D, HD, 1}; pg8::StaticOrder S; S.init(M, HEADS * 512, G, bx);
-          pg8::EpiRg E{XC, AU, b_rg_a, b_rg_x, sp8, D};
-          pg8::gemm_phase<pg8::EpiRg, pg8::StaticOrder, true, true>(lds + RING_OFF, g, S, E); }
-#endif
-#ifndef P4_NO_POOL
-        { pg8::Gemm g{POOLED, Wpool_t, M, D, PGD, D, PGD, 2}; pg8::StaticOrder S; S.init(M, D, G, bx);
-          pg8::EpiScale E{YP, D, pool_scale};
-          pg8::gemm_phase<pg8::EpiScale, pg8::StaticOrder, true, true>(lds + RING_OFF, g, S, E); }
-#endif
+#define P4_BODY do { \
+        { pg8::Gemm g{XC, Wrg_t, M, HEADS * 512, HD, D, HD, 1}; pg8::StaticOrder S; S.init(M, HEADS * 512, G, bx); \
+          pg8::EpiRg E{XC, AU, b_rg_a, b_rg_x, sp8, D}; \
+          pg8::gemm_phase<pg8::EpiRg, pg8::StaticOrder, true, true>(lds + RING_OFF, g, S, E); } \
+        { pg8::Gemm g{POOLED, Wpool_t, M, D, PGD, D, PGD, 2}; pg8::StaticOrder S; S.init(M, D, G, bx); \
+          pg8::EpiScale E{YP, D, pool_scale}; \
+          pg8::gemm_phase<pg8::EpiScale, pg8::StaticOrder, true, true>(lds + RING_OFF, g, S, E); } } while (0)
+        P4_BODY; if (DUP(4)) { P4_BODY; }
         if (BOTH(4)) GRID_BAR();
     }
 
-    if (IN(5)) {
-        for (int id = gw; id < BATCH * SCAN_NC * 32; id += NGW) { const int cgp = id & 31, chunk = (id >> 5) % SCAN_NC, b = id / (32 * SCAN_NC);
-            const int ch = cgp * 128 + lane * 2; const size_t row0 = (size_t)b * SEQ + (size_t)chunk * SCAN_T;
-            const v2u* p = (const v2u*)(AU + row0 * D + ch);
-            float S0 = 0.f, S1 = 0.f, h0 = 0.f, h1 = 0.f;
-#pragma unroll 16
-            for (int r = 0; r < SCAN_T; ++r) { const v2u w = p[(size_t)r * (D / 2)];
-                const float l0 = bf_lo(w.x), u0 = bf_hi(w.x), l1 = bf_lo(w.y), u1 = bf_hi(w.y);
-                h0 = pg8::fast_exp(l0) * h0 + u0; h1 = pg8::fast_exp(l1) * h1 + u1; S0 += l0; S1 += l1; }
+    if (IN(5)) REP(5) {
+        for (int id = gw; id < BATCH * SCAN_NC * 16; id += NGW) { const int cgp = id & 15, chunk = (id >> 4) % SCAN_NC, b = id / (16 * SCAN_NC);
+            const int ch = cgp * 256 + lane * 4; const size_t row0 = (size_t)b * SEQ + (size_t)chunk * SCAN_T;
+            const v4u* p = (const v4u*)(AU + row0 * D + ch);
+            float S[4] = {0.f, 0.f, 0.f, 0.f}, h[4] = {0.f, 0.f, 0.f, 0.f};
+#pragma unroll 8
+            for (int r = 0; r < SCAN_T; ++r) { const v4u w = p[(size_t)r * (D / 4)]; const unsigned ww[4] = {w.x, w.y, w.z, w.w};
+#pragma unroll
+                for (int j = 0; j < 4; ++j) { const float l = bf_lo(ww[j]), u = bf_hi(ww[j]); h[j] = pg8::fast_exp(l) * h[j] + u; S[j] += l; } }
             const size_t o = ((size_t)(b * SCAN_NC + chunk)) * D + ch;
-            *(f32x2*)(SCP + o) = (f32x2){pg8::fast_exp(S0), pg8::fast_exp(S1)}; *(f32x2*)(SCH + o) = (f32x2){h0, h1};
+            *(f32x4*)(SCP + o) = (f32x4){pg8::fast_exp(S[0]), pg8::fast_exp(S[1]), pg8::fast_exp(S[2]), pg8::fast_exp(S[3])}; *(f32x4*)(SCH + o) = (f32x4){h[0], h[1], h[2], h[3]};
         }
         if (BOTH(5)) GRID_BAR();
     }
 
-    if (IN(6)) {
-        for (int id = gw; id < BATCH * SCAN_NC * 32; id += NGW) { const int cgp = id & 31, chunk = (id >> 5) % SCAN_NC, b = id / (32 * SCAN_NC);
-            const int ch = cgp * 128 + lane * 2; const size_t row0 = (size_t)b * SEQ + (size_t)chunk * SCAN_T;
-            float h0 = 0.f, h1 = 0.f;
-            for (int c = 0; c < chunk; ++c) { const size_t o = ((size_t)(b * SCAN_NC + c)) * D + ch; const f32x2 P = *(const f32x2*)(SCP + o), Hh = *(const f32x2*)(SCH + o);
-                h0 = P.x * h0 + Hh.x; h1 = P.y * h1 + Hh.y; }
-            const v2u* p = (const v2u*)(AU + row0 * D + ch); const unsigned* gp = (const unsigned*)(PROJ + row0 * NIN + D + ch); unsigned* yo = (unsigned*)(YL + row0 * D + ch);
-#pragma unroll 16
-            for (int r = 0; r < SCAN_T; ++r) { const v2u w = p[(size_t)r * (D / 2)]; const unsigned gq = gp[(size_t)r * (NIN / 2)];
-                const float l0 = bf_lo(w.x), u0 = bf_hi(w.x), l1 = bf_lo(w.y), u1 = bf_hi(w.y);
-                h0 = pg8::fast_exp(l0) * h0 + u0; h1 = pg8::fast_exp(l1) * h1 + u1;
-                yo[(size_t)r * (D / 2)] = cvt_pk_bf16(h0 * pg8::gelu_tanh_(bf_lo(gq)), h1 * pg8::gelu_tanh_(bf_hi(gq))); }
+    if (IN(6)) REP(6) {
+        for (int id = gw; id < BATCH * SCAN_NC * 16; id += NGW) { const int cgp = id & 15, chunk = (id >> 4) % SCAN_NC, b = id / (16 * SCAN_NC);
+            const int ch = cgp * 256 + lane * 4; const size_t row0 = (size_t)b * SEQ + (size_t)chunk * SCAN_T;
+            f32x4 hc = {0.f, 0.f, 0.f, 0.f};
+#pragma unroll 8
+            for (int c = 0; c < chunk; ++c) { const size_t o = ((size_t)(b * SCAN_NC + c)) * D + ch; const f32x4 P = *(const f32x4*)(SCP + o), Hh = *(const f32x4*)(SCH + o); hc = P * hc + Hh; }
+            float h[4] = {hc.x, hc.y, hc.z, hc.w};
+            const v4u* p = (const v4u*)(AU + row0 * D + ch); const v2u* gp = (const v2u*)(PROJ + row0 * NIN + D + ch); v2u* yo = (v2u*)(YL + row0 * D + ch);
+#pragma unroll 8
+            for (int r = 0; r < SCAN_T; ++r) { const v4u w = p[(size_t)r * (D / 4)]; const v2u gq = gp[(size_t)r * (NIN / 4)]; const unsigned ww[4] = {w.x, w.y, w.z, w.w};
+                const float gg[4] = {bf_lo(gq.x), bf_hi(gq.x), bf_lo(gq.y), bf_hi(gq.y)}; float y[4];
+#pragma unroll
+                for (int j = 0; j < 4; ++j) { const float l = bf_lo(ww[j]), u = bf_hi(ww[j]); h[j] = pg8::fast_exp(l) * h[j] + u; y[j] = h[j] * pg8::gelu_tanh_(gg[j]); }
+                v2u o; o.x = cvt_pk_bf16(y[0], y[1]); o.y = cvt_pk_bf16(y[2], y[3]); yo[(size_t)r * (D / 4)] = o; }
         }
         if (BOTH(6)) GRID_BAR();
     }
 
     if (IN(7)) {
-        { pg8::Gemm g{YL, Wbl_t, M, D, D, D, D, 30}; pg8::StaticOrder S; S.init(M, D, G, bx);
-          pg8::EpiGate<false> E{MERGED, D, PROJ + 3 * D, NIN};
-          pg8::gemm_phase<pg8::EpiGate<false>, pg8::StaticOrder, true, true>(lds + RING_OFF, g, S, E); }
-        { pg8::Gemm g{YP, Wbp_t, M, D, D, D, D, 30}; pg8::StaticOrder S; S.init(M, D, G, bx);
-          pg8::EpiGate<true> E{MERGED, D, PROJ + 4 * D, NIN};
-          pg8::gemm_phase<pg8::EpiGate<true>, pg8::StaticOrder, true, true>(lds + RING_OFF, g, S, E); }
+#define P7_BODY do { \
+        { pg8::Gemm g{YL, Wbl_t, M, D, D, D, D, 30}; pg8::StaticOrder S; S.init(M, D, G, bx); \
+          pg8::EpiGate<false> E{MERGED, D, PROJ + 3 * D, NIN}; \
+          pg8::gemm_phase<pg8::EpiGate<false>, pg8::StaticOrder, true, true>(lds + RING_OFF, g, S, E); } \
+        { pg8::Gemm g{YP, Wbp_t, M, D, D, D, D, 30}; pg8::StaticOrder S; S.init(M, D, G, bx); \
+          pg8::EpiGate<true> E{MERGED, D, PROJ + 4 * D, NIN}; \
+          pg8::gemm_phase<pg8::EpiGate<true>, pg8::StaticOrder, true, true>(lds + RING_OFF, g, S, E); } } while (0)
+        P7_BODY; if (DUP(7)) { P7_BODY; }
         if (BOTH(7)) GRID_BAR();
     }
 
     if (IN(8)) {
-        pg8::Gemm g{MERGED, Wo_t, M, D, D, D, D, 30}; pg8::StaticOrder S; S.init(M, D, G, bx);
-        pg8::EpiPlain E{Y, D};
-        pg8::gemm_phase<pg8::EpiPlain, pg8::StaticOrder, true, true>(lds + RING_OFF, g, S, E);
+#define P8_BODY do { pg8::Gemm g{MERGED, Wo_t, M, D, D, D, D, 30}; pg8::StaticOrder S; S.init(M, D, G, bx); \
+        pg8::EpiPlain E{Y, D}; \
+        pg8::gemm_phase<pg8::EpiPlain, pg8::StaticOrder, true, true>(lds + RING_OFF, g, S, E); } while (0)
+        P8_BODY; if (DUP(8)) { P8_BODY; }
         if (BOTH(8)) GRID_BAR();
     }
 
-    if (IN(9)) {
+    if (IN(9)) REP(9) {
         {
             LAS float* cG = (LAS float*)lds; LAS float* cA = cG + D; LAS float* cB = cA + D;
             int cur_b = -1;
@@ -654,15 +738,27 @@
 #pragma unroll
                     for (int j = 0; j < 16; ++j) { const f32x4 y = {bf_lo(yv[j].x), bf_hi(yv[j].x), bf_lo(yv[j].y), bf_hi(yv[j].y)}; sy += dot4(y); }
                     const float rstdy = 1.0f / sqrtf(wave_sum(sy) * (1.0f / D) + RMS_EPS);
-                    float s1 = 0.f; f32x4* orow = (f32x4*)(out + row * D) + lane;
+                    float s1 = 0.f; v2u* orow = (v2u*)(X1B + row * D) + lane;
 #pragma unroll
                     for (int j = 0; j < 16; ++j) { const f32x4 y = {bf_lo(yv[j].x), bf_hi(yv[j].x), bf_lo(yv[j].y), bf_hi(yv[j].y)}; const f32x4 gq = ((const LAS f32x4*)cG)[lane + 64 * j];
-                        v[j] = v[j] + gq * (y * rstdy); s1 += dot4(v[j]); orow[64 * j] = v[j]; }
+                        v[j] = v[j] + gq * (y * rstdy); s1 += dot4(v[j]); v2u w; w.x = cvt_pk_bf16(v[j].x, v[j].y); w.y = cvt_pk_bf16(v[j].z, v[j].w); orow[64 * j] = w; }
                     const float rstd1 = 1.0f / sqrtf(wave_sum(s1) * (1.0f / D) + RMS_EPS);
                     v2u* o8 = (v2u*)(U + row * D) + lane;
+#if FAKEQ
+                    float am = 0.f;
+#pragma unroll
+                    for (int j = 0; j < 16; ++j) { const f32x4 a = ((const LAS f32x4*)cA)[lane + 64 * j], bb = ((const LAS f32x4*)cB)[lane + 64 * j]; v[j] = v[j] * rstd1 * a + bb;
+                        am = fmaxf(fmaxf(am, fmaxf(fabsf(v[j].x), fabsf(v[j].y))), fmaxf(fabsf(v[j].z), fabsf(v[j].w))); }
+#pragma unroll
+                    for (int o = 1; o < 64; o <<= 1) am = fmaxf(am, __shfl_xor(am, o));
+                    am = fmaxf(am, 1e-30f); const float qs = am * (1.0f / 127.0f), qi = 127.0f / am;
+#pragma unroll
+                    for (int j = 0; j < 16; ++j) { v2u w; w.x = cvt_pk_bf16(fq8(v[j].x, qi, qs), fq8(v[j].y, qi, qs)); w.y = cvt_pk_bf16(fq8(v[j].z, qi, qs), fq8(v[j].w, qi, qs)); o8[64 * j] = w; }
+#else
 #pragma unroll
                     for (int j = 0; j < 16; ++j) { const f32x4 a = ((const LAS f32x4*)cA)[lane + 64 * j], bb = ((const LAS f32x4*)cB)[lane + 64 * j]; const f32x4 o = v[j] * rstd1 * a + bb;
                         v2u w; w.x = cvt_pk_bf16(o.x, o.y); w.y = cvt_pk_bf16(o.z, o.w); o8[64 * j] = w; }
+#endif
                 }
             }
         }
@@ -670,23 +766,29 @@
         {
             LAS float* scr = (LAS float*)(lds + wave * 16384);
             int itbase = 0;
+#if FAKEQ
+            transpose_matrix<1>(w_gu, D, NGU, Wgu_t, D, 0, scr, lane, gw, NGW, itbase, cmax_gu);
+#else
             transpose_matrix<1>(w_gu, D, NGU, Wgu_t, D, 0, scr, lane, gw, NGW, itbase);
+#endif
             transpose_matrix<0>(w_dn, DFF, D, Wdn_t, DFF, 0, scr, lane, gw, NGW, itbase);
         }
         if (BOTH(9)) GRID_BAR();
     }
 
     if (IN(10)) {
-        pg8::Gemm g{U, Wgu_t, M, NGU, D, D, D, 30}; pg8::StaticOrder S; S.init(M, NGU, G, bx);
-        pg8::EpiSwiglu E{H, DFF};
-        pg8::gemm_phase<pg8::EpiSwiglu, pg8::StaticOrder, true, true>(lds + RING_OFF, g, S, E);
+#define P10_BODY do { pg8::Gemm g{U, Wgu_t, M, NGU, D, D, D, 30}; pg8::StaticOrder S; S.init(M, NGU, G, bx); \
+        pg8::EpiSwiglu E{H, DFF}; \
+        pg8::gemm_phase<pg8::EpiSwiglu, pg8::StaticOrder, true, true>(lds + RING_OFF, g, S, E); } while (0)
+        P10_BODY; if (DUP(10)) { P10_BODY; }
         if (BOTH(10)) GRID_BAR();
     }
 
     if (IN(11)) {
-        pg8::Gemm g{H, Wdn_t, M, D, DFF, DFF, DFF, 30}; pg8::StaticOrder S; S.init(M, D, G, bx);
-        pg8::EpiPlain E{Y2, D};
-        pg8::gemm_phase<pg8::EpiPlain, pg8::StaticOrder, true, true>(lds + RING_OFF, g, S, E);
+#define P11_BODY do { pg8::Gemm g{H, Wdn_t, M, D, DFF, DFF, DFF, 30}; pg8::StaticOrder S; S.init(M, D, G, bx); \
+        pg8::EpiPlain E{Y2, D}; \
+        pg8::gemm_phase<pg8::EpiPlain, pg8::StaticOrder, true, true>(lds + RING_OFF, g, S, E); } while (0)
+        P11_BODY; if (DUP(11)) { P11_BODY; }
         if (BOTH(11)) GRID_BAR();
     }
 
@@ -699,10 +801,10 @@
                 for (int i = tid; i < D; i += NWAVES * 64) cG[i] = mod[b * NMOD + 5 * D + i] * g_ffn_post[i];
                 __syncthreads(); cur_b = b; }
             for (int r = wave; r < 64; r += NWAVES) { const size_t row = (size_t)chunk * 64 + r;
-                f32x4* xr = (f32x4*)(out + row * D) + lane; const v2u* yr = (const v2u*)(Y2 + row * D) + lane;
+                f32x4* xr = (f32x4*)(out + row * D) + lane; const v2u* yr = (const v2u*)(Y2 + row * D) + lane; const v2u* x1r = (const v2u*)(X1B + row * D) + lane;
                 f32x4 v[16]; v2u yv[16]; float sy = 0.f;
 #pragma unroll
-                for (int j = 0; j < 16; ++j) { v[j] = xr[64 * j]; yv[j] = yr[64 * j]; }
+                for (int j = 0; j < 16; ++j) { const v2u q = x1r[64 * j]; v[j] = (f32x4){bf_lo(q.x), bf_hi(q.x), bf_lo(q.y), bf_hi(q.y)}; yv[j] = yr[64 * j]; }
 #pragma unroll
                 for (int j = 0; j < 16; ++j) { const f32x4 y = {bf_lo(yv[j].x), bf_hi(yv[j].x), bf_lo(yv[j].y), bf_hi(yv[j].y)}; sy += dot4(y); }
                 const float rstdy = 1.0f / sqrtf(wave_sum(sy) * (1.0f / D) + RMS_EPS);
```

Measured after the change: 8.066 ms. -3.4%, faster.
